# Optimization experiments

Hardware: AMD Instinct MI355X
Metric: run time of the kernel (lower is better)

The kernel has to match this reference:

```python
"""One inference step of a 4-layer hybrid decoder trunk for two request groups that share all weights.

Layer i uses token mixer (i mod 2): even layers use native sparse attention (NSA: compressed-block,
selected-block top-k with gathered blocks, sliding-window), odd layers use the Griffin RG-LRU recurrent block.
Every layer is then followed by a causal ConvFFN (gated GeLU MLP with a width-3 causal depthwise convolution
between the up-projection and the activation). Normalisation is DeepNorm post-LayerNorm
x <- LN(alpha*x + f(x)). After the channel mixer a Gemma-3n style per-layer input embedding is added:
x <- x + sigmoid(x W_gate) * (p[i] W_proj). No positional encoding is added to attention scores (NoPE).

Inputs
  x_prompt (BATCH, SEQ, D_MODEL)             positions 0..SEQ-1
  x_sample (DEC_BATCH, DEC_SEQ, D_MODEL)     positions PAST_LEN..PAST_LEN+DEC_SEQ-1
  cache_nsa_kv (N_ATTN_LAYERS, n_pool_pages, PAGE_SIZE, 4, KV_GROUPS, HEAD_DIM)
      paged past rows [k_cmp, v_cmp, k_sel, v_sel]
  cache_nsa_win (N_ATTN_LAYERS, DEC_BATCH, min(WINDOW, PAST_LEN), 2, KV_GROUPS, HEAD_DIM)  [k_win, v_win]
  state_rglru_h (N_REC_LAYERS, DEC_BATCH, D_RNN)
  state_rglru_conv (N_REC_LAYERS, DEC_BATCH, RG_CONV - 1, D_RNN)
  state_ffn_conv (DEPTH, DEC_BATCH, FFN_CONV - 1, 2 * D_FF)
  page_table (DEC_BATCH, PAST_LEN // PAGE_SIZE) int32
  p_prompt (DEPTH, BATCH, SEQ, D_PLE), p_sample (DEPTH, DEC_BATCH, DEC_SEQ, D_PLE)
  weights (see setup_inputs)

Returns the tuple
  (y_prompt (BATCH, SEQ, D_MODEL),
   y_sample (DEC_BATCH, DEC_SEQ, D_MODEL),
   kv_rows_prompt (N_ATTN_LAYERS, BATCH, SEQ, 4, KV_GROUPS, HEAD_DIM),
   kv_rows_sample (N_ATTN_LAYERS, DEC_BATCH, DEC_SEQ, 4, KV_GROUPS, HEAD_DIM),
   win_prompt (N_ATTN_LAYERS, BATCH, min(WINDOW, SEQ), 2, KV_GROUPS, HEAD_DIM),
   win_sample (N_ATTN_LAYERS, DEC_BATCH, min(WINDOW, PAST_LEN), 2, KV_GROUPS, HEAD_DIM),
   rglru_h_prompt (N_REC_LAYERS, BATCH, D_RNN), rglru_h_sample (N_REC_LAYERS, DEC_BATCH, D_RNN),
   rglru_conv_prompt (N_REC_LAYERS, BATCH, RG_CONV - 1, D_RNN),
   rglru_conv_sample (N_REC_LAYERS, DEC_BATCH, RG_CONV - 1, D_RNN),
   ffn_conv_prompt (DEPTH, BATCH, FFN_CONV - 1, 2 * D_FF),
   ffn_conv_sample (DEPTH, DEC_BATCH, FFN_CONV - 1, 2 * D_FF))
"""
import jax, jax.numpy as jnp
from jax import lax

D_MODEL = 1024
BATCH = 8
SEQ = 2048
DEPTH = 4
DEC_BATCH = 128
DEC_SEQ = 4
PAST_LEN = 2048
PAGE_SIZE = 128

N_MIXERS = 2
N_ATTN_LAYERS = (DEPTH + 1) // 2
N_REC_LAYERS = DEPTH // 2
N_HEADS = 16
HEAD_DIM = D_MODEL // N_HEADS
KV_GROUPS = 2
HEADS_PER_GROUP = N_HEADS // KV_GROUPS
CMP_BLOCK = 32
CMP_STRIDE = 16
CMP_HIDDEN = 256
SEL_BLOCK = 64
SEL_TOPK = 16
WINDOW = 512
Q_BLOCK = 64
NSA_Q_COLS = N_HEADS * HEAD_DIM
NSA_KV_COLS = 6 * KV_GROUPS * HEAD_DIM
NSA_IN_COLS = NSA_Q_COLS + NSA_KV_COLS + 3 * N_HEADS
ATTN_SCALE = HEAD_DIM ** -0.5
FORCE_SCORE = 1e6
NEG_INF = -1e30
D_RNN = D_MODEL
RG_BLOCKS = 4
RG_BLOCK_DIM = D_RNN // RG_BLOCKS
RG_CONV = 4
RG_C = 8.0
D_FF = 3 * D_MODEL
FFN_CONV = 3
D_PLE = 256
ALPHA = (2 * DEPTH) ** 0.25
BETA = (8 * DEPTH) ** -0.25
LN_EPS = 1e-5


def layer_norm(x, g, b):
    xf = x.astype(jnp.float32)
    mu = jnp.mean(xf, axis=-1, keepdims=True)
    var = jnp.mean(jnp.square(xf - mu), axis=-1, keepdims=True)
    y = (xf - mu) * lax.rsqrt(var + LN_EPS) * g.astype(jnp.float32) + b.astype(jnp.float32)
    return y.astype(x.dtype)


def masked_softmax(s, mask):
    s = jnp.where(mask, s, NEG_INF)
    m = jnp.max(s, axis=-1, keepdims=True)
    e = jnp.where(mask, jnp.exp(s - m), 0.0)
    return e / jnp.maximum(jnp.sum(e, axis=-1, keepdims=True), 1e-30)


def causal_dwconv(u, w, b, prev):
    K = w.shape[0]
    T = u.shape[1]
    ext = jnp.concatenate([prev.astype(u.dtype), u], axis=1)
    out = b + ext[:, 0:T] * w[0]
    for k in range(1, K):
        out = out + ext[:, k:k + T] * w[k]
    return out, ext[:, T:]


def nsa_project(x, w_in):
    B, T, _ = x.shape
    proj = x @ w_in
    q = proj[..., :NSA_Q_COLS].reshape(B, T, KV_GROUPS, HEADS_PER_GROUP, HEAD_DIM)
    kv = proj[..., NSA_Q_COLS:NSA_Q_COLS + NSA_KV_COLS].reshape(B, T, 6, KV_GROUPS, HEAD_DIM)
    gates = jax.nn.sigmoid(proj[..., NSA_Q_COLS + NSA_KV_COLS:]).reshape(B, T, KV_GROUPS, HEADS_PER_GROUP, 3)
    return q, kv, gates


def compress(rows, pe, w1, b1, w2):
    nc = (rows.shape[1] - CMP_BLOCK) // CMP_STRIDE + 1
    idx = jnp.arange(nc)[:, None] * CMP_STRIDE + jnp.arange(CMP_BLOCK)[None, :]
    blk = rows[:, idx] + pe[:, None, :]
    hid = jax.nn.gelu(jnp.einsum('bclgd,ldh->bcgh', blk, w1) + b1)
    return jnp.einsum('bcgh,hd->bcgd', hid, w2)


def nsa_keys(rows, cmp):
    pe, w1, b1, w2 = cmp
    B, Tk = rows.shape[:2]
    kc = compress(rows[:, :, 0], pe[0], w1[0], b1[0], w2[0])
    vc = compress(rows[:, :, 1], pe[1], w1[1], b1[1], w2[1])
    nc = kc.shape[1]
    c_start = jnp.arange(nc) * CMP_STRIDE
    c_end = c_start + (CMP_BLOCK - 1)
    ns = -(-Tk // SEL_BLOCK)
    b_start = jnp.arange(ns) * SEL_BLOCK
    overlap = ((c_start[:, None] < b_start[None, :] + SEL_BLOCK)
               & (c_end[:, None] >= b_start[None, :])).astype(jnp.float32)
    sel = jnp.pad(rows[:, :, 2:4], ((0, 0), (0, ns * SEL_BLOCK - Tk), (0, 0), (0, 0), (0, 0)))
    sel = sel.reshape(B, ns, SEL_BLOCK, 2, KV_GROUPS, HEAD_DIM).transpose(3, 0, 4, 1, 2, 5)
    return (kc, vc, c_end, sel[0], sel[1], overlap)


def nsa_attend(q, gates, q_pos, ctx, kw, vw, w_pos):
    kc, vc, c_end, ks, vs, overlap = ctx
    B, Q = q.shape[:2]
    ns = ks.shape[2]
    f32 = jnp.float32
    s_c = jnp.einsum('bqghd,bcgd->bghqc', q, kc).astype(f32) * ATTN_SCALE
    p_c = masked_softmax(s_c, c_end[None, :] <= q_pos[:, None])
    o_c = jnp.einsum('bghqc,bcgd->bqghd', p_c.astype(vc.dtype), vc)
    imp = jnp.einsum('bghqc,cn->bgqn', p_c, overlap)
    blk = jnp.arange(ns)[None, :]
    cur = (q_pos // SEL_BLOCK)[:, None]
    imp = jnp.where((blk == 0) | (blk == cur) | (blk == cur - 1), FORCE_SCORE, imp)
    imp = jnp.where(blk > cur, -1.0, imp)
    n_top = min(SEL_TOPK, ns)
    _, idx = lax.top_k(imp, n_top)
    bi = jnp.arange(B)[:, None, None, None]
    gi = jnp.arange(KV_GROUPS)[None, :, None, None]
    k_sel = ks[bi, gi, idx].reshape(B, KV_GROUPS, Q, n_top * SEL_BLOCK, HEAD_DIM)
    v_sel = vs[bi, gi, idx].reshape(B, KV_GROUPS, Q, n_top * SEL_BLOCK, HEAD_DIM)
    s_pos = (idx[..., None] * SEL_BLOCK + jnp.arange(SEL_BLOCK)).reshape(B, KV_GROUPS, Q, n_top * SEL_BLOCK)
    s_s = jnp.einsum('bqghd,bgqkd->bghqk', q, k_sel).astype(f32) * ATTN_SCALE
    p_s = masked_softmax(s_s, (s_pos <= q_pos[None, None, :, None])[:, :, None])
    o_s = jnp.einsum('bghqk,bgqkd->bqghd', p_s.astype(v_sel.dtype), v_sel)
    s_w = jnp.einsum('bqghd,bwgd->bghqw', q, kw).astype(f32) * ATTN_SCALE
    dist = q_pos[:, None] - w_pos[None, :]
    p_w = masked_softmax(s_w, (dist >= 0) & (dist <= WINDOW) & (w_pos[None, :] >= 0))
    o_w = jnp.einsum('bghqw,bwgd->bqghd', p_w.astype(vw.dtype), vw)
    g = gates.astype(o_c.dtype)
    return g[..., 0:1] * o_c + g[..., 1:2] * o_s + g[..., 2:3] * o_w


def nsa_prompt(x, w_in, w_out, cmp):
    B, T, _ = x.shape
    q, kv, gates = nsa_project(x, w_in)
    ctx = nsa_keys(kv[:, :, :4], cmp)
    kw_pad = jnp.pad(kv[:, :, 4:6], ((0, 0), (WINDOW, 0), (0, 0), (0, 0), (0, 0)))
    nb = T // Q_BLOCK
    qb = q.reshape(B, nb, Q_BLOCK, KV_GROUPS, HEADS_PER_GROUP, HEAD_DIM).swapaxes(0, 1)
    gb = gates.reshape(B, nb, Q_BLOCK, KV_GROUPS, HEADS_PER_GROUP, 3).swapaxes(0, 1)

    def block(args):
        qc, gc, c = args
        start = c * Q_BLOCK
        kwc = lax.dynamic_slice_in_dim(kw_pad, start, WINDOW + Q_BLOCK, axis=1)
        q_pos = start + jnp.arange(Q_BLOCK)
        w_pos = start - WINDOW + jnp.arange(WINDOW + Q_BLOCK)
        return nsa_attend(qc, gc, q_pos, ctx, kwc[:, :, 0], kwc[:, :, 1], w_pos)

    o = lax.map(block, (qb, gb, jnp.arange(nb)))
    o = o.swapaxes(0, 1).reshape(B, T, N_HEADS * HEAD_DIM)
    return o @ w_out, kv[:, :, :4], kv[:, T - min(WINDOW, T):, 4:6]


def nsa_sample(x, kv_pool, page_table, win_buf, w_in, w_out, cmp):
    B, S, _ = x.shape
    q, kv, gates = nsa_project(x, w_in)
    past = kv_pool[page_table]
    past = past.reshape(B, -1, 4, KV_GROUPS, HEAD_DIM)
    P = past.shape[1]
    rows = jnp.concatenate([past.astype(kv.dtype), kv[:, :, :4]], axis=1)
    ctx = nsa_keys(rows, cmp)
    Wb = win_buf.shape[1]
    kw = jnp.concatenate([win_buf.astype(kv.dtype), kv[:, :, 4:6]], axis=1)
    q_pos = P + jnp.arange(S)
    w_pos = P - Wb + jnp.arange(Wb + S)
    o = nsa_attend(q, gates, q_pos, ctx, kw[:, :, 0], kw[:, :, 1], w_pos)
    return o.reshape(B, S, N_HEADS * HEAD_DIM) @ w_out, kv[:, :, :4], kw[:, S:]


def rglru_scan(x, h0, ga_w, ga_b, gx_w, gx_b, lam):
    B, T, _ = x.shape
    f32 = jnp.float32
    xb = x.reshape(B, T, RG_BLOCKS, RG_BLOCK_DIM)
    r = jax.nn.sigmoid((jnp.einsum('btnc,ncd->btnd', xb, ga_w).reshape(B, T, D_RNN) + ga_b).astype(f32))
    i = jax.nn.sigmoid((jnp.einsum('btnc,ncd->btnd', xb, gx_w).reshape(B, T, D_RNN) + gx_b).astype(f32))
    log_a = -RG_C * r * jax.nn.softplus(-lam.astype(f32))
    a = jnp.exp(log_a)
    u = jnp.sqrt(-jnp.expm1(2.0 * log_a)) * i * x.astype(f32)

    def step(h, au):
        a_t, u_t = au
        h = a_t * h + u_t
        return h, h

    h_last, hs = lax.scan(step, h0.astype(f32), (a.swapaxes(0, 1), u.swapaxes(0, 1)))
    return hs.swapaxes(0, 1).astype(x.dtype), h_last.astype(h0.dtype)


def rglru_block(x, h0, conv_prev, w_in, conv_w, conv_b, ga_w, ga_b, gx_w, gx_b, lam, w_out):
    u = x @ w_in
    gate_br, rec_br = u[..., :D_RNN], u[..., D_RNN:]
    rec, conv_state = causal_dwconv(rec_br, conv_w, conv_b, conv_prev)
    h, h_last = rglru_scan(rec, h0, ga_w, ga_b, gx_w, gx_b, lam)
    return (h * jax.nn.gelu(gate_br)) @ w_out, h_last, conv_state


def conv_ffn(x, prev, w_up, conv_w, conv_b, w_down):
    u, state = causal_dwconv(x @ w_up, conv_w, conv_b, prev)
    return (jax.nn.gelu(u[..., :D_FF]) * u[..., D_FF:]) @ w_down, state


def layer_tail(x, mix, ffn_prev, p, ln_mg, ln_mb, ln_fg, ln_fb, w_up, conv_w, conv_b, w_down, w_proj, w_gate):
    h = layer_norm(ALPHA * x + mix, ln_mg, ln_mb)
    f, ffn_state = conv_ffn(h, ffn_prev, w_up, conv_w, conv_b, w_down)
    h = layer_norm(ALPHA * h + f, ln_fg, ln_fb)
    return h + jax.nn.sigmoid(h @ w_gate) * (p @ w_proj), ffn_state


def setup_inputs(seed: int = 0) -> dict:
    key = jax.random.key(seed)
    keys = iter(jax.random.split(key, 64))

    def nrm(shape, scale):
        return jax.random.normal(next(keys), shape, jnp.float32) * scale

    n_pages = PAST_LEN // PAGE_SIZE
    n_pool = (DEC_BATCH * n_pages * 5) // 4
    win_buf = min(WINDOW, PAST_LEN)
    A, R = N_ATTN_LAYERS, N_REC_LAYERS
    x_prompt = nrm((BATCH, SEQ, D_MODEL), 1.0)
    x_sample = nrm((DEC_BATCH, DEC_SEQ, D_MODEL), 1.0)
    cache_nsa_kv = nrm((A, n_pool, PAGE_SIZE, 4, KV_GROUPS, HEAD_DIM), 1.0)
    cache_nsa_win = nrm((A, DEC_BATCH, win_buf, 2, KV_GROUPS, HEAD_DIM), 1.0)
    state_rglru_h = nrm((R, DEC_BATCH, D_RNN), 0.5)
    state_rglru_conv = nrm((R, DEC_BATCH, RG_CONV - 1, D_RNN), 1.0)
    state_ffn_conv = nrm((DEPTH, DEC_BATCH, FFN_CONV - 1, 2 * D_FF), 1.0)
    page_table = jax.random.permutation(next(keys), n_pool)[:DEC_BATCH * n_pages]
    page_table = page_table.reshape(DEC_BATCH, n_pages).astype(jnp.int32)
    p_prompt = nrm((DEPTH, BATCH, SEQ, D_PLE), 1.0)
    p_sample = nrm((DEPTH, DEC_BATCH, DEC_SEQ, D_PLE), 1.0)
    u = jax.random.uniform(next(keys), (R, D_RNN), jnp.float32, 0.9, 0.999)
    s = u ** (1.0 / RG_C)
    rg_lambda = jnp.log(s) - jnp.log1p(-s)
    return {
        'x_prompt': x_prompt,
        'x_sample': x_sample,
        'cache_nsa_kv': cache_nsa_kv,
        'cache_nsa_win': cache_nsa_win,
        'state_rglru_h': state_rglru_h,
        'state_rglru_conv': state_rglru_conv,
        'state_ffn_conv': state_ffn_conv,
        'page_table': page_table,
        'p_prompt': p_prompt,
        'p_sample': p_sample,
        'nsa_w_in': nrm((A, D_MODEL, NSA_IN_COLS), D_MODEL ** -0.5),
        'nsa_w_out': nrm((A, N_HEADS * HEAD_DIM, D_MODEL), BETA * (N_HEADS * HEAD_DIM) ** -0.5),
        'nsa_cmp_pe': nrm((A, 2, CMP_BLOCK, HEAD_DIM), 0.1),
        'nsa_cmp_w1': nrm((A, 2, CMP_BLOCK, HEAD_DIM, CMP_HIDDEN), (CMP_BLOCK * HEAD_DIM) ** -0.5),
        'nsa_cmp_b1': nrm((A, 2, CMP_HIDDEN), 0.01),
        'nsa_cmp_w2': nrm((A, 2, CMP_HIDDEN, HEAD_DIM), CMP_HIDDEN ** -0.5),
        'rg_w_in': nrm((R, D_MODEL, 2 * D_RNN), D_MODEL ** -0.5),
        'rg_conv_w': nrm((R, RG_CONV, D_RNN), RG_CONV ** -0.5),
        'rg_conv_b': nrm((R, D_RNN), 0.01),
        'rg_gate_a_w': nrm((R, RG_BLOCKS, RG_BLOCK_DIM, RG_BLOCK_DIM), RG_BLOCK_DIM ** -0.5),
        'rg_gate_a_b': nrm((R, D_RNN), 0.01),
        'rg_gate_x_w': nrm((R, RG_BLOCKS, RG_BLOCK_DIM, RG_BLOCK_DIM), RG_BLOCK_DIM ** -0.5),
        'rg_gate_x_b': nrm((R, D_RNN), 0.01),
        'rg_lambda': rg_lambda,
        'rg_w_out': nrm((R, D_RNN, D_MODEL), BETA * D_RNN ** -0.5),
        'ffn_w_up': nrm((DEPTH, D_MODEL, 2 * D_FF), D_MODEL ** -0.5),
        'ffn_conv_w': nrm((DEPTH, FFN_CONV, 2 * D_FF), FFN_CONV ** -0.5),
        'ffn_conv_b': nrm((DEPTH, 2 * D_FF), 0.01),
        'ffn_w_down': nrm((DEPTH, D_FF, D_MODEL), BETA * D_FF ** -0.5),
        'ln_mix_g': 1.0 + nrm((DEPTH, D_MODEL), 0.05),
        'ln_mix_b': nrm((DEPTH, D_MODEL), 0.02),
        'ln_ffn_g': 1.0 + nrm((DEPTH, D_MODEL), 0.05),
        'ln_ffn_b': nrm((DEPTH, D_MODEL), 0.02),
        'ple_w_proj': nrm((DEPTH, D_PLE, D_MODEL), 0.5 * D_PLE ** -0.5),
        'ple_w_gate': nrm((DEPTH, D_MODEL, D_MODEL), D_MODEL ** -0.5),
    }


def reference(x_prompt, x_sample, cache_nsa_kv, cache_nsa_win, state_rglru_h, state_rglru_conv,
              state_ffn_conv, page_table, p_prompt, p_sample,
              nsa_w_in, nsa_w_out, nsa_cmp_pe, nsa_cmp_w1, nsa_cmp_b1, nsa_cmp_w2,
              rg_w_in, rg_conv_w, rg_conv_b, rg_gate_a_w, rg_gate_a_b, rg_gate_x_w, rg_gate_x_b,
              rg_lambda, rg_w_out,
              ffn_w_up, ffn_conv_w, ffn_conv_b, ffn_w_down,
              ln_mix_g, ln_mix_b, ln_ffn_g, ln_ffn_b, ple_w_proj, ple_w_gate):
    xp, xs = x_prompt, x_sample
    bp = xp.shape[0]
    kv_p, kv_s, win_p, win_s = [], [], [], []
    h_p, h_s, rc_p, rc_s = [], [], [], []
    fc_p, fc_s = [], []
    for i in range(DEPTH):
        j = i // N_MIXERS
        if i % N_MIXERS == 0:
            cmp = (nsa_cmp_pe[j], nsa_cmp_w1[j], nsa_cmp_b1[j], nsa_cmp_w2[j])
            mix_p, rows_p, wnd_p = nsa_prompt(xp, nsa_w_in[j], nsa_w_out[j], cmp)
            mix_s, rows_s, wnd_s = nsa_sample(xs, cache_nsa_kv[j], page_table, cache_nsa_win[j],
                                              nsa_w_in[j], nsa_w_out[j], cmp)
            kv_p.append(rows_p)
            kv_s.append(rows_s)
            win_p.append(wnd_p)
            win_s.append(wnd_s)
        else:
            rg = (rg_w_in[j], rg_conv_w[j], rg_conv_b[j], rg_gate_a_w[j], rg_gate_a_b[j],
                  rg_gate_x_w[j], rg_gate_x_b[j], rg_lambda[j], rg_w_out[j])
            h0 = jnp.zeros((bp, D_RNN), jnp.float32)
            c0 = jnp.zeros((bp, RG_CONV - 1, D_RNN), xp.dtype)
            mix_p, hl_p, cs_p = rglru_block(xp, h0, c0, *rg)
            mix_s, hl_s, cs_s = rglru_block(xs, state_rglru_h[j], state_rglru_conv[j], *rg)
            h_p.append(hl_p)
            h_s.append(hl_s)
            rc_p.append(cs_p)
            rc_s.append(cs_s)
        tail = (ln_mix_g[i], ln_mix_b[i], ln_ffn_g[i], ln_ffn_b[i], ffn_w_up[i], ffn_conv_w[i],
                ffn_conv_b[i], ffn_w_down[i], ple_w_proj[i], ple_w_gate[i])
        f0 = jnp.zeros((bp, FFN_CONV - 1, 2 * D_FF), xp.dtype)
        xp, fs_p = layer_tail(xp, mix_p, f0, p_prompt[i], *tail)
        xs, fs_s = layer_tail(xs, mix_s, state_ffn_conv[i], p_sample[i], *tail)
        fc_p.append(fs_p)
        fc_s.append(fs_s)
    return (xp, xs,
            jnp.stack(kv_p), jnp.stack(kv_s),
            jnp.stack(win_p), jnp.stack(win_s),
            jnp.stack(h_p), jnp.stack(h_s),
            jnp.stack(rc_p), jnp.stack(rc_s),
            jnp.stack(fc_p), jnp.stack(fc_s))
```

## Files before the change

kernel.hip:

```cpp
#include <hip/hip_runtime.h>
#include <cstdio>
#include <cstdint>

#ifndef MK_ONE_LAUNCH
#define MK_ONE_LAUNCH 1
#endif

#define LAS __attribute__((address_space(3)))
#define GAS __attribute__((address_space(1)))
typedef unsigned short bf16_t;
typedef short bf16x8 __attribute__((ext_vector_type(8)));
typedef short s16x4 __attribute__((ext_vector_type(4)));
typedef float f32x4 __attribute__((ext_vector_type(4)));
typedef float f32x2 __attribute__((ext_vector_type(2)));
typedef float f32x16 __attribute__((ext_vector_type(16)));
typedef unsigned u32x4 __attribute__((ext_vector_type(4)));
typedef unsigned u32x2 __attribute__((ext_vector_type(2)));

constexpr int D = 1024, BATCH = 8, SEQ = 2048, DEPTH = 4, DECB = 128, DECS = 4, PAST = 2048, PAGE = 128;
constexpr int MP = BATCH * SEQ, MS = DECB * DECS, MT = MP + MS;
constexpr int NPOOL = 2560, NPAGES = 16;
constexpr int DFF = 3072, DPLE = 256;
constexpr int NSA_N = 1840, NSA_NP = 2048;
constexpr float ALPHA = 1.6817928305074290f;
constexpr float LN_EPS = 1e-5f;
constexpr float QSCALE = 0.125f * 1.4426950408889634f;

constexpr size_t O_YP = 0;
constexpr size_t O_YS = O_YP + (size_t)MP * D;
constexpr size_t O_KVP = O_YS + (size_t)MS * D;
constexpr size_t O_KVS = O_KVP + (size_t)2 * MP * 512;
constexpr size_t O_WINP = O_KVS + (size_t)2 * MS * 512;
constexpr size_t O_WINS = O_WINP + (size_t)2 * BATCH * 512 * 256;
constexpr size_t O_HP = O_WINS + (size_t)2 * DECB * 512 * 256;
constexpr size_t O_HS = O_HP + (size_t)2 * BATCH * D;
constexpr size_t O_RCP = O_HS + (size_t)2 * DECB * D;
constexpr size_t O_RCS = O_RCP + (size_t)2 * BATCH * 3 * D;
constexpr size_t O_FCP = O_RCS + (size_t)2 * DECB * 3 * D;
constexpr size_t O_FCS = O_FCP + (size_t)4 * BATCH * 2 * 6144;
constexpr size_t O_END = O_FCS + (size_t)4 * DECB * 2 * 6144;
static_assert(O_END == 78053376, "output size");

constexpr size_t MiB = 1u << 20;
constexpr size_t WS_CTL = 0, CTL_ZERO_BYTES = 1 * MiB;
constexpr size_t WS_W_NSA_IN = 2 * MiB;
constexpr size_t WS_W_NSA_OUT = WS_W_NSA_IN + 8 * MiB;
constexpr size_t WS_W_CMP1 = WS_W_NSA_OUT + 4 * MiB;
constexpr size_t WS_W_CMP2 = WS_W_CMP1 + 4 * MiB;
constexpr size_t WS_W_RG_IN = WS_W_CMP2 + 1 * MiB;
constexpr size_t WS_W_RG_G = WS_W_RG_IN + 8 * MiB;
constexpr size_t WS_W_RG_OUT = WS_W_RG_G + 2 * MiB;
constexpr size_t WS_W_UP = WS_W_RG_OUT + 4 * MiB;
constexpr size_t WS_W_DOWN = WS_W_UP + 48 * MiB;
constexpr size_t WS_W_PROJ = WS_W_DOWN + 24 * MiB;
constexpr size_t WS_W_GATE = WS_W_PROJ + 2 * MiB;
constexpr size_t WS_B1PART = WS_W_GATE + 8 * MiB;
constexpr size_t WS_X32 = WS_B1PART + 1 * MiB;
constexpr size_t WS_XB = WS_X32 + 66 * MiB;
constexpr size_t WS_PB = WS_XB + 33 * MiB;
constexpr size_t WS_PP = WS_PB + 33 * MiB;
constexpr size_t WS_CS = WS_PP + 132 * MiB;
constexpr size_t WS_HIDS = WS_CS + 257 * MiB;
constexpr size_t WS_KCS = WS_HIDS + 64 * MiB;
constexpr size_t WS_QB = WS_KCS + 16 * MiB;
constexpr size_t WS_KV6 = WS_QB + 33 * MiB;
constexpr size_t WS_KVS = WS_KV6 + 25 * MiB;
constexpr size_t WS_G32 = WS_KVS + 1 * MiB;
constexpr size_t WS_HIDP = WS_G32 + 4 * MiB;
constexpr size_t WS_KCP = WS_HIDP + 2 * MiB;
constexpr size_t WS_OB = WS_KCP + 1 * MiB;
constexpr size_t WS_PRE = WS_OB + 33 * MiB;
constexpr size_t WS_H32 = WS_PRE + 66 * MiB;
constexpr size_t WS_HB = WS_H32 + 66 * MiB;
constexpr size_t WS_U = WS_HB + 33 * MiB;
constexpr size_t WS_ACT = WS_U + 198 * MiB;
constexpr size_t WS_GG = WS_ACT + 99 * MiB;
constexpr size_t WS_RECB = WS_GG + 33 * MiB;
constexpr size_t WS_REC = WS_RECB + 33 * MiB;
constexpr size_t WS_AA = WS_REC + 33 * MiB;
constexpr size_t WS_UU = WS_AA + 66 * MiB;
constexpr size_t WS_CA = WS_UU + 66 * MiB;
constexpr size_t WS_CH = WS_CA + 1 * MiB;
constexpr size_t WS_HG = WS_CH + 1 * MiB;
constexpr size_t WS_END = WS_HG + 33 * MiB;

constexpr int CW_BAR = 4096;

constexpr int RING_BYTES = 131072;
constexpr int LDSCTL_OFF = RING_BYTES, MISC_OFF = LDSCTL_OFF + 320;
constexpr int LDS_B1P_OFF = RING_BYTES + 1024;
constexpr int LDS_BYTES = 147456;
constexpr int NWAVES = 8;

__device__ __forceinline__ unsigned f2bf(float f) { unsigned u = __builtin_bit_cast(unsigned, f); return (u + 0x7fffu + ((u >> 16) & 1u)) >> 16; }
__device__ __forceinline__ unsigned pk2(float lo, float hi) { return f2bf(lo) | (f2bf(hi) << 16); }
__device__ __forceinline__ float bf2f(unsigned short h) { return __builtin_bit_cast(float, (unsigned)h << 16); }
__device__ __forceinline__ float bflo(unsigned w) { return __builtin_bit_cast(float, w << 16); }
__device__ __forceinline__ float bfhi(unsigned w) { return __builtin_bit_cast(float, w & 0xffff0000u); }
__device__ __forceinline__ float sigm(float x) { return 1.f / (1.f + __expf(-x)); }
__device__ __forceinline__ float gelu_t(float x) { const float u = 0.7978845608028654f * (x + 0.044715f * x * x * x); return x / (1.f + __expf(-2.f * u)); }
__device__ __forceinline__ float ex2(float x) { return __builtin_amdgcn_exp2f(x); }
#define LDS_WAIT() asm volatile("s_waitcnt lgkmcnt(0)" ::: "memory")
#define VM_WAIT() asm volatile("s_waitcnt vmcnt(0)" ::: "memory")

namespace pg8 {
constexpr int BM = 256, BK = 64, HALF = 128, HTB = HALF * BK * 2, STAGE_BYTES = 8 * HTB, NXCD = 8, WGM = 8;
__host__ __device__ __forceinline__ int lds_byte(int r, int c) { const int st = (r >> 4) * 2 + (c >> 5), rr = r & 15, cc = c & 31, ob = rr * 64 + cc * 2; return st * 1024 + (ob ^ (((ob >> 9) & 1) << 5)); }
__host__ __device__ __forceinline__ void stage_rc(int b, int& R, int& C) { const int st = b / 1024, sb = b % 1024, swz = sb ^ (((sb >> 9) & 1) << 5); R = (st >> 1) * 16 + swz / 64; C = (st & 1) * 32 + (swz % 64) / 2; }
__host__ __device__ __forceinline__ int perm32(int rho) { const int n = rho >> 4, i = rho & 15; return 8 * (i >> 2) + 4 * n + (i & 3); }

struct Unit { int pm, pn; long aoff, boff; };
struct Gemm { const bf16_t* A; const bf16_t* Bt; int lda, ldb, K; };

struct Sched {
    int nM, nN, nwg, G, c;
    long a_tile, b_tile;
    int a_pn_mul; long a_pn_bytes;
    int b_pm_mul; long b_pm_bytes;
    __device__ void init(int nM_, int nN_, int G_, int c_, int lda, int ldb) {
        nM = nM_; nN = nN_; nwg = nM * nN; G = G_; c = c_; a_tile = (long)BM * lda * 2; b_tile = (long)BM * ldb * 2;
        a_pn_mul = 0; a_pn_bytes = 0; b_pm_mul = 0; b_pm_bytes = 0; }
    __device__ static constexpr int rmul(int div) { return (65536 + div - 1) / div; }
    __device__ bool next(int i, Unit& u) const {
        const long L = (long)i * G + c; if (L >= nwg) return false;
        int wgid = (int)L; { const int q = nwg / NXCD, r = nwg % NXCD, xcd = wgid % NXCD, off = wgid / NXCD; wgid = (xcd < r ? xcd * (q + 1) : r * (q + 1) + (xcd - r) * q) + off; }
        const int nig = WGM * nN, gid = wgid / nig, fm = gid * WGM, gsz = (nM - fm) < WGM ? (nM - fm) : WGM;
        u.pm = fm + ((wgid % nig) % gsz); u.pn = (wgid % nig) / gsz;
        u.aoff = (long)u.pm * a_tile + (long)((u.pn * a_pn_mul) >> 16) * a_pn_bytes; u.boff = (long)u.pn * b_tile + (long)((u.pm * b_pm_mul) >> 16) * b_pm_bytes;
        return true; }
};

template <class Epi>
__device__ __forceinline__ void gemm_phase(LAS unsigned char* lds, const Gemm g, const Sched& S, const Epi& E) {
    int tid_ = threadIdx.x; asm volatile("" : "+v"(tid_));
    const int tid = tid_, wid = __builtin_amdgcn_readfirstlane(tid >> 6), lane = tid & 63, wr = wid >> 2, wc = wid & 3, fr = lane & 15, fq = lane >> 4;
    int K_ = g.K; asm volatile("" : "+s"(K_));
    const int K = K_, nt = K / BK;
    unsigned voffA, voffB;
    { int R, C; stage_rc(tid * 16, R, C); const int Rb = (R & ~31) + perm32(R & 31); voffA = (unsigned)(R * g.lda + C) * 2u; voffB = (unsigned)(Rb * g.ldb + C) * 2u; }
    const size_t piecevoffA = (size_t)64 * g.lda * 2, piecevoffB = (size_t)64 * g.ldb * 2;
    const size_t kstep = (size_t)(BK * 2);
    const size_t hstepA = (size_t)HALF * g.lda * 2, hstepB = (size_t)HALF * g.ldb * 2;
    const unsigned ldsw = (unsigned)wid * 1024u;
    const int aoff = lds_byte(wr * 64 + fr, fq * 8), boff = lds_byte(wc * 32 + fr, fq * 8);
#define PG8_SA(b, h) (((b) * 2 + (h)) * HTB)
#define PG8_SB(b, h) ((4 + (b) * 2 + (h)) * HTB)
#define PG8_STAGE_(bufoff, gbase, voff, piece) do { \
        __builtin_amdgcn_global_load_lds((const unsigned*)((const char*)(gbase) + (voff)), (LAS unsigned*)(lds + (bufoff) + ldsw), 16, 0, 0); \
        __builtin_amdgcn_global_load_lds((const unsigned*)((const char*)(gbase) + (piece) + (voff)), (LAS unsigned*)(lds + (bufoff) + ldsw + 8192), 16, 0, 0); } while (0)
#define PG8_STAGE(bufoff, gbase, voff) PG8_STAGE_(bufoff, gbase, voff, piece##voff)
#define PG8_LDA(dst, b, h) do { _Pragma("unroll") for (int m = 0; m < 4; ++m) _Pragma("unroll") for (int k = 0; k < 2; ++k) dst[m][k] = *(const LAS bf16x8*)(lds + PG8_SA(b, h) + aoff + m * 2048 + k * 1024); } while (0)
#define PG8_LDB(dst, b, h) do { _Pragma("unroll") for (int n = 0; n < 2; ++n) _Pragma("unroll") for (int k = 0; k < 2; ++k) dst[n][k] = *(const LAS bf16x8*)(lds + PG8_SB(b, h) + boff + n * 2048 + k * 1024); } while (0)
#define PG8_MMA(ai, bj, At, Bt) do { __builtin_amdgcn_s_setprio(1); _Pragma("unroll") for (int m = 0; m < 4; ++m) _Pragma("unroll") for (int n = 0; n < 2; ++n) _Pragma("unroll") for (int k = 0; k < 2; ++k) \
        acc[ai][bj][m][n] = __builtin_amdgcn_mfma_f32_16x16x32_bf16(Bt[n][k], At[m][k], acc[ai][bj][m][n], 0, 0, 0); __builtin_amdgcn_s_setprio(0); } while (0)
#define PG8_WAIT_V(n) asm volatile("s_waitcnt vmcnt(" #n ")" ::: "memory")
#define PG8_WAIT_L(n) asm volatile("s_waitcnt lgkmcnt(" #n ")" ::: "memory")
#define PG8_BAR __builtin_amdgcn_s_barrier()
#define PG8_SCHED __builtin_amdgcn_sched_barrier(0)
    Unit cur, nxt; int ui = 0;
    if (!S.next(0, cur)) return;
    f32x4 acc[2][2][4][2];
#pragma unroll
    for (int a = 0; a < 2; ++a)
#pragma unroll
        for (int b = 0; b < 2; ++b)
#pragma unroll
            for (int m = 0; m < 4; ++m)
#pragma unroll
                for (int n = 0; n < 2; ++n) acc[a][b][m][n] = (f32x4){0.f, 0.f, 0.f, 0.f};
    bf16x8 At[4][2], B0[2][2], B1[2][2];
    const char* cA = (const char*)g.A + cur.aoff; const char* cB = (const char*)g.Bt + cur.boff;
    PG8_STAGE(PG8_SB(0, 0), cB, voffB); PG8_STAGE(PG8_SB(0, 1), cB + hstepB, voffB); PG8_STAGE(PG8_SA(0, 0), cA, voffA); PG8_STAGE(PG8_SA(0, 1), cA + hstepA, voffA);
    if (wr == 1) PG8_BAR;
    PG8_WAIT_V(2); PG8_BAR;
    PG8_STAGE(PG8_SB(1, 0), cB + kstep, voffB); PG8_STAGE(PG8_SA(1, 0), cA + kstep, voffA); PG8_STAGE(PG8_SB(1, 1), cB + hstepB + kstep, voffB);
    PG8_WAIT_V(6); PG8_BAR;
    for (;;) {
        const bool has_next = S.next(ui + 1, nxt);
        const char* nA = has_next ? (const char*)g.A + nxt.aoff : cA; const char* nB = has_next ? (const char*)g.Bt + nxt.boff : cB;
        for (int t = 0; t < nt; t += 2) {
            const bool last = (t == nt - 2);
            const char* a1 = cA + (size_t)(t + 1) * kstep;
            const char* a2 = last ? nA : cA + (size_t)(t + 2) * kstep; const char* b2 = last ? nB : cB + (size_t)(t + 2) * kstep;
            const char* a3 = a2 + kstep; const char* b3 = b2 + kstep;
            PG8_LDB(B0, 0, 0); PG8_LDB(B1, 0, 1); PG8_SCHED; PG8_LDA(At, 0, 0); PG8_STAGE(PG8_SA(1, 1), a1 + hstepA, voffA);
            PG8_WAIT_V(8); PG8_WAIT_L(0); PG8_BAR; PG8_MMA(0, 0, At, B0); PG8_MMA(0, 1, At, B1); PG8_BAR; PG8_SCHED;
            PG8_LDA(At, 0, 1); PG8_STAGE(PG8_SB(0, 0), b2, voffB); PG8_STAGE(PG8_SB(0, 1), b2 + hstepB, voffB); PG8_STAGE(PG8_SA(0, 0), a2, voffA);
            PG8_WAIT_V(8); PG8_WAIT_L(0); PG8_BAR; PG8_MMA(1, 0, At, B0); PG8_MMA(1, 1, At, B1); PG8_BAR; PG8_SCHED;
            PG8_LDB(B0, 1, 0); PG8_LDB(B1, 1, 1); PG8_SCHED; PG8_LDA(At, 1, 0); PG8_STAGE(PG8_SA(0, 1), a2 + hstepA, voffA);
            PG8_WAIT_V(8); PG8_WAIT_L(0); PG8_BAR; PG8_MMA(0, 0, At, B0); PG8_MMA(0, 1, At, B1); PG8_BAR; PG8_SCHED;
            PG8_LDA(At, 1, 1); PG8_STAGE(PG8_SB(1, 0), b3, voffB); PG8_STAGE(PG8_SB(1, 1), b3 + hstepB, voffB); PG8_STAGE(PG8_SA(1, 0), a3, voffA);
            PG8_WAIT_V(8); PG8_WAIT_L(0); PG8_BAR; PG8_MMA(1, 0, At, B0); PG8_MMA(1, 1, At, B1); PG8_BAR; PG8_SCHED;
        }
        if (wr == 0) PG8_BAR;
        E(acc, cur, wr, wc, fr, fq);
        if (!has_next) break;
#pragma unroll
        for (int a = 0; a < 2; ++a)
#pragma unroll
            for (int b = 0; b < 2; ++b)
#pragma unroll
                for (int m = 0; m < 4; ++m)
#pragma unroll
                    for (int n = 0; n < 2; ++n) acc[a][b][m][n] = (f32x4){0.f, 0.f, 0.f, 0.f};
        cur = nxt; cA = nA; cB = nB; ++ui;
        if (wr == 1) PG8_BAR;
    }
    PG8_WAIT_V(0);
    PG8_BAR;
#undef PG8_SA
#undef PG8_SB
#undef PG8_STAGE
#undef PG8_STAGE_
#undef PG8_LDA
#undef PG8_LDB
#undef PG8_MMA
#undef PG8_WAIT_V
#undef PG8_WAIT_L
#undef PG8_BAR
#undef PG8_SCHED
}

__device__ __forceinline__ u32x4 pack8(const f32x4& v0, const f32x4& v1) { u32x4 w; w.x = pk2(v0[0], v0[1]); w.y = pk2(v0[2], v0[3]); w.z = pk2(v1[0], v1[1]); w.w = pk2(v1[2], v1[3]); return w; }
#define EPI_PIECES(...) \
    _Pragma("unroll") for (int ai = 0; ai < 2; ++ai) _Pragma("unroll") for (int m = 0; m < 4; ++m) { const int rowU = u.pm * BM + ai * HALF + m * 16; (void)rowU; \
        _Pragma("unroll") for (int bj = 0; bj < 2; ++bj) { const f32x4 v0 = acc[ai][bj][m][0], v1 = acc[ai][bj][m][1]; (void)v0; (void)v1; __VA_ARGS__ } \
        asm volatile("" ::: "memory"); }
#define ST_F32X8(ptr, a, b) do { *(f32x4*)(ptr) = (a); *(f32x4*)((ptr) + 16) = (b); } while (0)

template <bool BA> struct EpiBf16G {
    bf16_t* O; int ldc; const LAS float* bias; int bias_pm_shift;
    __device__ __forceinline__ void operator()(const f32x4 (&acc)[2][2][4][2], const Unit& u, int wr, int wc, int fr, int fq) const {
        const LAS float* bp0 = BA ? bias + (u.pm >> bias_pm_shift) * 256 + wc * 32 + 8 * fq : nullptr;
        const unsigned lo = (unsigned)(((wr * 64 + fr) * ldc + wc * 32 + 8 * fq) * 2);
        EPI_PIECES(
            char* op = (char*)O + ((size_t)rowU * ldc + u.pn * BM + bj * HALF) * 2;
            f32x4 a = v0; f32x4 b = v1;
            if (BA) { const LAS float* bp = bp0 + bj * HALF;
                _Pragma("unroll") for (int e = 0; e < 4; ++e) { a[e] = gelu_t(a[e] + bp[e]); b[e] = gelu_t(b[e] + bp[4 + e]); } }
            *(u32x4*)(op + lo) = pack8(a, b); )
    }
};

struct EpiNsaIn {
    bf16_t* QB; bf16_t* KV6; bf16_t* KVS; float* G32; float* out; int j;
    __device__ __forceinline__ void operator()(const f32x4 (&acc)[2][2][4][2], const Unit& u, int wr, int wc, int fr, int fq) const {
        const bool samp = u.pm >= MP / BM; const int rowL = wr * 64 + fr, colL = wc * 32 + 8 * fq;
        if (u.pn < 4) {
            const unsigned lo = (unsigned)((rowL * 1024 + colL) * 2);
            EPI_PIECES( char* op = (char*)QB + ((size_t)rowU * 1024 + u.pn * BM + bj * HALF) * 2; *(u32x4*)(op + lo) = pack8(v0 * QSCALE, v1 * QSCALE); )
        } else if (u.pn < 7) {
            const int gg = wc >> 1, d = (wc & 1) * 32 + 8 * fq;
            if (!samp) {
                const int b = u.pm >> 3; const bool wintail = (u.pm & 7) >= 6;
                const unsigned lo_kv = (unsigned)(((gg * 2048 + rowL) * 64 + d) * 2), lo_o = (unsigned)((rowL * 512 + colL) * 4), lo_w = (unsigned)((rowL * 256 + colL) * 4);
                EPI_PIECES(
                    const int kc0 = u.pn * BM + bj * HALF - 1024, comp = kc0 >> 7, tU = rowU & 2047;
                    char* kp = (char*)KV6 + ((size_t)((comp * 8 + b) * 2 * 2048 + tU) * 64) * 2; *(u32x4*)(kp + lo_kv) = pack8(v0, v1);
                    if (comp < 4) { char* op = (char*)(out + O_KVP) + ((size_t)((j * BATCH + b) * SEQ + tU) * 512 + kc0) * 4; ST_F32X8(op + lo_o, v0, v1); }
                    else if (wintail) { char* op = (char*)(out + O_WINP) + ((size_t)((j * BATCH + b) * 512 + (tU - (SEQ - 512))) * 256 + (kc0 - 512)) * 4; ST_F32X8(op + lo_w, v0, v1); } )
            } else {
                const unsigned lo_s = (unsigned)((rowL * 768 + colL) * 2), lo_o = (unsigned)((rowL * 512 + colL) * 4), lo_w = (unsigned)((((rowL >> 2) * 512 + (rowL & 3)) * 256 + colL) * 4);
                EPI_PIECES(
                    const int kc0 = u.pn * BM + bj * HALF - 1024, comp = kc0 >> 7, srU = rowU - MP;
                    char* sp = (char*)KVS + ((size_t)srU * 768 + kc0) * 2; *(u32x4*)(sp + lo_s) = pack8(v0, v1);
                    if (comp < 4) { char* op = (char*)(out + O_KVS) + ((size_t)(j * MS + srU) * 512 + kc0) * 4; ST_F32X8(op + lo_o, v0, v1); }
                    else { char* op = (char*)(out + O_WINS) + ((size_t)((j * DECB + (srU >> 2)) * 512 + 508) * 256 + (kc0 - 512)) * 4; ST_F32X8(op + lo_w, v0, v1); } )
            }
        } else {
            const unsigned lo = (unsigned)((rowL * 48 + colL) * 4);
            if (colL < 48) {
#pragma unroll
                for (int ai = 0; ai < 2; ++ai)
#pragma unroll
                    for (int m = 0; m < 4; ++m) { const int rowU = u.pm * BM + ai * HALF + m * 16; char* op = (char*)G32 + (size_t)rowU * 48 * 4;
                        f32x4 a = acc[ai][0][m][0], b = acc[ai][0][m][1];
#pragma unroll
                        for (int e = 0; e < 4; ++e) { a[e] = sigm(a[e]); b[e] = sigm(b[e]); }
                        ST_F32X8(op + lo, a, b); }
            }
        }
    }
};

struct EpiResid {
    const float* base; float* pre;
    __device__ __forceinline__ void operator()(const f32x4 (&acc)[2][2][4][2], const Unit& u, int wr, int wc, int fr, int fq) const {
        const unsigned lo = (unsigned)(((wr * 64 + fr) * D + wc * 32 + 8 * fq) * 4);
        EPI_PIECES(
            const size_t uo = ((size_t)rowU * D + u.pn * BM + bj * HALF) * 4; const char* bp = (const char*)base + uo; char* op = (char*)pre + uo;
            const f32x4 b0 = *(const f32x4*)(bp + lo), b1 = *(const f32x4*)(bp + lo + 16);
            ST_F32X8(op + lo, b0 * ALPHA + v0, b1 * ALPHA + v1); )
    }
};

struct EpiUp {
    bf16_t* U; float* out; int layer;
    __device__ __forceinline__ void operator()(const f32x4 (&acc)[2][2][4][2], const Unit& u, int wr, int wc, int fr, int fq) const {
        const bool samp = u.pm >= MP / BM; const int rowL = wr * 64 + fr, colL = wc * 32 + 8 * fq;
        const unsigned lo = (unsigned)((rowL * 6144 + colL) * 2);
        EPI_PIECES(
            const int ncU = bj * DFF + u.pn * 128;
            char* op = (char*)U + ((size_t)rowU * 6144 + ncU) * 2; *(u32x4*)(op + lo) = pack8(v0, v1);
            if (!samp) { if ((u.pm & 7) == 7 && ai == 1 && m == 3 && rowL >= 64 + 14) { const int b = u.pm >> 3, tt = rowL - (64 + 14);
                    float* o = out + O_FCP + ((size_t)(layer * BATCH + b) * 2 + tt) * 6144 + ncU + colL; ST_F32X8((char*)o, v0, v1); } }
            else { const int sr = rowU - MP + rowL, b = sr >> 2, s = sr & 3;
                if (s >= 2) { float* o = out + O_FCS + ((size_t)(layer * DECB + b) * 2 + (s - 2)) * 6144 + ncU + colL; ST_F32X8((char*)o, v0, v1); } } )
    }
};

struct EpiPle {
    const float* h2; const bf16_t* pp; float* x32; bf16_t* xb; float* out; int last;
    __device__ __forceinline__ void operator()(const f32x4 (&acc)[2][2][4][2], const Unit& u, int wr, int wc, int fr, int fq) const {
        const unsigned le = (unsigned)((wr * 64 + fr) * D + wc * 32 + 8 * fq);
        EPI_PIECES(
            const size_t ue = (size_t)rowU * D + u.pn * BM + bj * HALF;
            const char* hp = (const char*)h2 + ue * 4; const char* ppp = (const char*)pp + ue * 2;
            const f32x4 h0 = *(const f32x4*)(hp + le * 4), h1 = *(const f32x4*)(hp + le * 4 + 16); const u32x4 pw = *(const u32x4*)(ppp + le * 2);
            f32x4 r0; f32x4 r1;
            r0[0] = h0[0] + sigm(v0[0]) * bflo(pw.x); r0[1] = h0[1] + sigm(v0[1]) * bfhi(pw.x); r0[2] = h0[2] + sigm(v0[2]) * bflo(pw.y); r0[3] = h0[3] + sigm(v0[3]) * bfhi(pw.y);
            r1[0] = h1[0] + sigm(v1[0]) * bflo(pw.z); r1[1] = h1[1] + sigm(v1[1]) * bfhi(pw.z); r1[2] = h1[2] + sigm(v1[2]) * bflo(pw.w); r1[3] = h1[3] + sigm(v1[3]) * bfhi(pw.w);
            if (last) { char* op = (char*)(out + O_YP) + ue * 4; ST_F32X8(op + le * 4, r0, r1); }
            else { char* xp = (char*)x32 + ue * 4; ST_F32X8(xp + le * 4, r0, r1); char* bp = (char*)xb + ue * 2; *(u32x4*)(bp + le * 2) = pack8(r0, r1); } )
    }
};

struct EpiRgIn {
    bf16_t* GG; bf16_t* RECB; float* out; int j;
    __device__ __forceinline__ void operator()(const f32x4 (&acc)[2][2][4][2], const Unit& u, int wr, int wc, int fr, int fq) const {
        const bool samp = u.pm >= MP / BM; const int rowL = wr * 64 + fr, colL = wc * 32 + 8 * fq;
        const unsigned lo = (unsigned)((rowL * D + colL) * 2);
        if (u.pn < 4) {
            EPI_PIECES( char* op = (char*)GG + ((size_t)rowU * D + u.pn * BM + bj * HALF) * 2; f32x4 a = v0; f32x4 b = v1;
                _Pragma("unroll") for (int e = 0; e < 4; ++e) { a[e] = gelu_t(a[e]); b[e] = gelu_t(b[e]); }
                *(u32x4*)(op + lo) = pack8(a, b); )
        } else {
            EPI_PIECES(
                const int cU = (u.pn - 4) * BM + bj * HALF;
                char* op = (char*)RECB + ((size_t)rowU * D + cU) * 2; *(u32x4*)(op + lo) = pack8(v0, v1);
                if (!samp) { if ((u.pm & 7) == 7 && ai == 1 && m == 3 && rowL >= 64 + 13) { const int b = u.pm >> 3, tt = rowL - (64 + 13);
                        float* o = out + O_RCP + ((size_t)(j * BATCH + b) * 3 + tt) * D + cU + colL; ST_F32X8((char*)o, v0, v1); } }
                else { const int sr = rowU - MP + rowL, b = sr >> 2, s = sr & 3;
                    if (s >= 1) { float* o = out + O_RCS + ((size_t)(j * DECB + b) * 3 + (s - 1)) * D + cU + colL; ST_F32X8((char*)o, v0, v1); } } )
        }
    }
};

struct EpiRgGate {
    float* AA; float* UU;
    __device__ __forceinline__ void operator()(const f32x4 (&acc)[2][2][4][2], const Unit& u, int wr, int wc, int fr, int fq) const {
        const unsigned lo = (unsigned)(((wr * 64 + fr) * D + wc * 32 + 8 * fq) * 4); const int cU = (u.pn >> 1) * 256 + (u.pn & 1) * 128;
        EPI_PIECES( char* op = (char*)(bj ? UU : AA) + ((size_t)rowU * D + cU) * 4; ST_F32X8(op + lo, v0, v1); )
    }
};
}

#define XB_TMO      128
#define XB_XCNT(j)  (256  + 64 * (j))
#define XB_XSUB(j)  (1280 + 64 * (j))
#define XB_XGEN(j)  (2304 + 64 * (j))
#define XB_TOP      3328
#define XB_TOPGEN   3392
#define XCD_BAR_WORDS 3456
#define XB_SPIN_CAP (1u << 18)
__device__ __forceinline__ unsigned xb_ld(unsigned* p)              { return __hip_atomic_load(p, __ATOMIC_RELAXED, __HIP_MEMORY_SCOPE_AGENT); }
__device__ __forceinline__ unsigned xb_add(unsigned* p, unsigned v) { return __hip_atomic_fetch_add(p, v, __ATOMIC_RELAXED, __HIP_MEMORY_SCOPE_AGENT); }
__device__ __forceinline__ unsigned xb_xcc_id() { return (unsigned)__builtin_amdgcn_s_getreg((3 << 11) | 20) & 0xFu; }
#define XB_SPIN(cond, bar) do { unsigned _sp = 0; while (cond) { __builtin_amdgcn_s_sleep(1); \
    if ((++_sp & 255u) == 0u) { if (xb_ld(&(bar)[XB_TMO])) break; if (_sp > XB_SPIN_CAP) { atomicAdd(&(bar)[XB_TMO], 1u); break; } } } } while (0)
struct XcdBarrier { unsigned* bar; unsigned x; volatile LAS unsigned* st; };
__device__ __forceinline__ XcdBarrier xcd_barrier_post(unsigned* bar, volatile LAS unsigned* st) {
    XcdBarrier b; b.bar = bar; b.x = xb_xcc_id(); b.st = st;
    if (threadIdx.x == 0) (void)xb_add(&bar[XB_XCNT(b.x)], 1u);
    return b;
}
__device__ __forceinline__ void xcd_barrier_complete(unsigned* bar, unsigned x, unsigned& nloc, unsigned& nx) {
    const unsigned G = gridDim.x * gridDim.y * gridDim.z;
    unsigned sum, cnt, mine, sp = 0u;
    for (;;) {
        sum = 0u; cnt = 0u; mine = 0u;
#pragma unroll
        for (unsigned j = 0; j < 16; ++j) { const unsigned c = xb_ld(&bar[XB_XCNT(j)]); sum += c; cnt += (c > 0u) ? 1u : 0u; mine = (j == x) ? c : mine; }
        if (sum == G) break;
        __builtin_amdgcn_s_sleep(1);
        if ((++sp & 255u) == 0u) { if (xb_ld(&bar[XB_TMO])) break; if (sp > XB_SPIN_CAP) { atomicAdd(&bar[XB_TMO], 1u); break; } }
    }
    nloc = mine > 0u ? mine : 1u; nx = cnt > 0u ? cnt : 1u;
}
__device__ __forceinline__ void xcd_barrier(const XcdBarrier& b) {
    asm volatile("s_waitcnt vmcnt(0)" ::: "memory");
    __syncthreads();
    if (threadIdx.x == 0) {
        unsigned* bar = b.bar;
        __builtin_amdgcn_s_waitcnt(0);
        unsigned nloc = b.st[0], nx = b.st[1];
        if (nloc == 0u) { xcd_barrier_complete(bar, b.x, nloc, nx); b.st[0] = nloc; b.st[1] = nx; }
        const unsigned old = xb_add(&bar[XB_XSUB(b.x)], 1u);
        const unsigned gen = old / nloc;
        if (old + 1u == (gen + 1u) * nloc) {
            __builtin_amdgcn_fence(__ATOMIC_RELEASE, "agent");
            asm volatile("s_waitcnt vmcnt(0)" ::: "memory");
            const unsigned og = xb_add(&bar[XB_TOP], 1u);
            const unsigned tg = og / nx;
            if (og + 1u == (tg + 1u) * nx) xb_add(&bar[XB_TOPGEN], 1u);
            else XB_SPIN(xb_ld(&bar[XB_TOPGEN]) == tg, bar);
            __builtin_amdgcn_fence(__ATOMIC_ACQUIRE, "agent");
            xb_add(&bar[XB_XGEN(b.x)], 1u);
            asm volatile("s_waitcnt vmcnt(0)" ::: "memory");
        } else {
            XB_SPIN(xb_ld(&bar[XB_XGEN(b.x)]) == gen, bar);
            __builtin_amdgcn_fence(__ATOMIC_ACQUIRE, "agent");
            asm volatile("s_waitcnt vmcnt(0)" ::: "memory");
        }
    }
    __syncthreads();
}

struct Args { const void* in[35]; float* out; unsigned char* ws; int ph_lo, ph_hi; };
struct Frame {
    LAS unsigned char* lds; int tid, lane, wave, vcu, G;
    unsigned char* ws; float* out;
};
__device__ __forceinline__ float wave_sum(float v) {
#pragma unroll
    for (int o = 1; o < 64; o <<= 1) v += __shfl_xor(v, o);
    return v;
}

__device__ __forceinline__ const void* in_ptr(int k) {
    const void* const __attribute__((address_space(4)))* p = (const void* const __attribute__((address_space(4)))*)__builtin_amdgcn_kernarg_segment_ptr();
    asm volatile("" : "+s"(k));
    return p[k];
}
__device__ __forceinline__ void tr_item(const float* W, int ldw, int k0, int n_src0, int n_valid, bf16_t* WT, int ldt, int dst_row0, LAS float* scr, int lane) {
#pragma unroll 8
    for (int i = 0; i < 32; ++i) { const int kk = 2 * i + (lane >> 5), nn = lane & 31; scr[kk * 33 + nn] = (nn < n_valid) ? W[(size_t)(k0 + kk) * ldw + n_src0 + nn] : 0.f; }
    LDS_WAIT(); asm volatile("" ::: "memory");
    const int c = lane & 7;
#pragma unroll
    for (int jj = 0; jj < 4; ++jj) { const int n = (lane >> 3) + 8 * jj; const LAS float* s = scr + (8 * c) * 33 + n;
        u32x4 o; o.x = pk2(s[0 * 33], s[1 * 33]); o.y = pk2(s[2 * 33], s[3 * 33]); o.z = pk2(s[4 * 33], s[5 * 33]); o.w = pk2(s[6 * 33], s[7 * 33]);
        *(u32x4*)(WT + (size_t)(dst_row0 + n) * ldt + k0 + 8 * c) = o; }
    LDS_WAIT(); asm volatile("" ::: "memory");
}

__device__ __forceinline__ void p0_prologue(Frame& F) {
    unsigned char* ws = F.ws;
    LAS float* scr = (LAS float*)(F.lds + F.wave * 16384);
    const int gw = F.vcu * NWAVES + F.wave, NGW = F.G * NWAVES, lane = F.lane;
    constexpr int I_NSA_IN = 16 * 64, I_SQ = 16 * 32, I_CMP1 = 32 * 8, I_CMP2 = 4 * 2, I_RG_IN = 16 * 64, I_RG_G = 4 * 8, I_UP = 16 * 192, I_DOWN = 48 * 32, I_PROJ = 4 * 32;
    constexpr int NITEMS = 2 * I_NSA_IN + 2 * I_SQ + 4 * I_CMP1 + 4 * I_CMP2 + 2 * I_RG_IN + 16 * I_RG_G + 2 * I_SQ + 4 * I_UP + 4 * I_DOWN + 4 * I_PROJ + 4 * I_SQ;
    for (int it = gw; it < NITEMS; it += NGW) {
        int r = it;
        if (r < 2 * I_NSA_IN) { const int j = r / I_NSA_IN, q = r % I_NSA_IN, kb = q / 64, nb = q % 64; const int nv = NSA_N - 32 * nb;
            tr_item((const float*)in_ptr(10) + (size_t)j * 1024 * NSA_N, NSA_N, 64 * kb, 32 * nb, nv < 0 ? 0 : (nv > 32 ? 32 : nv), (bf16_t*)(ws + WS_W_NSA_IN) + (size_t)j * NSA_NP * 1024, 1024, 32 * nb, scr, lane); continue; } r -= 2 * I_NSA_IN;
        if (r < 2 * I_SQ) { const int j = r / I_SQ, q = r % I_SQ, kb = q / 32, nb = q % 32;
            tr_item((const float*)in_ptr(11) + (size_t)j * 1024 * 1024, 1024, 64 * kb, 32 * nb, 32, (bf16_t*)(ws + WS_W_NSA_OUT) + (size_t)j * 1024 * 1024, 1024, 32 * nb, scr, lane); continue; } r -= 2 * I_SQ;
        if (r < 4 * I_CMP1) { const int mt = r / I_CMP1, q = r % I_CMP1, kb = q / 8, nb = q % 8;
            tr_item((const float*)in_ptr(13) + (size_t)mt * 2048 * 256, 256, 64 * kb, 32 * nb, 32, (bf16_t*)(ws + WS_W_CMP1) + (size_t)mt * 256 * 2048, 2048, 32 * nb, scr, lane); continue; } r -= 4 * I_CMP1;
        if (r < 4 * I_CMP2) { const int mt = r / I_CMP2, q = r % I_CMP2, kb = q / 2, nb = q % 2;
            tr_item((const float*)in_ptr(15) + (size_t)mt * 256 * 64, 64, 64 * kb, 32 * nb, 32, (bf16_t*)(ws + WS_W_CMP2) + (size_t)mt * 64 * 256, 256, 32 * nb, scr, lane); continue; } r -= 4 * I_CMP2;
        if (r < 2 * I_RG_IN) { const int j = r / I_RG_IN, q = r % I_RG_IN, kb = q / 64, nb = q % 64;
            tr_item((const float*)in_ptr(16) + (size_t)j * 1024 * 2048, 2048, 64 * kb, 32 * nb, 32, (bf16_t*)(ws + WS_W_RG_IN) + (size_t)j * 2048 * 1024, 1024, 32 * nb, scr, lane); continue; } r -= 2 * I_RG_IN;
        if (r < 16 * I_RG_G) { const int mt = r / I_RG_G, q = r % I_RG_G, kb = q / 8, nt = q % 8; const int j = mt >> 3, src = (mt >> 2) & 1, nb = mt & 3;
            const float* W = (const float*)in_ptr(src ? 21 : 19) + (size_t)(j * 4 + nb) * 256 * 256;
            tr_item(W, 256, 64 * kb, 32 * nt, 32, (bf16_t*)(ws + WS_W_RG_G) + (size_t)j * 8 * 256 * 256, 256, (nb * 2 + nt / 4) * 256 + src * 128 + (nt % 4) * 32, scr, lane); continue; } r -= 16 * I_RG_G;
        if (r < 2 * I_SQ) { const int j = r / I_SQ, q = r % I_SQ, kb = q / 32, nb = q % 32;
            tr_item((const float*)in_ptr(24) + (size_t)j * 1024 * 1024, 1024, 64 * kb, 32 * nb, 32, (bf16_t*)(ws + WS_W_RG_OUT) + (size_t)j * 1024 * 1024, 1024, 32 * nb, scr, lane); continue; } r -= 2 * I_SQ;
        if (r < 4 * I_UP) { const int i = r / I_UP, q = r % I_UP, kb = q / 192, nt = q % 192; const int n0 = 32 * nt, half = n0 / DFF, within = n0 % DFF;
            tr_item((const float*)in_ptr(25) + (size_t)i * 1024 * 6144, 6144, 64 * kb, n0, 32, (bf16_t*)(ws + WS_W_UP) + (size_t)i * 6144 * 1024, 1024, (within / 128) * 256 + half * 128 + (within % 128), scr, lane); continue; } r -= 4 * I_UP;
        if (r < 4 * I_DOWN) { const int i = r / I_DOWN, q = r % I_DOWN, kb = q / 32, nb = q % 32;
            tr_item((const float*)in_ptr(28) + (size_t)i * 3072 * 1024, 1024, 64 * kb, 32 * nb, 32, (bf16_t*)(ws + WS_W_DOWN) + (size_t)i * 1024 * 3072, 3072, 32 * nb, scr, lane); continue; } r -= 4 * I_DOWN;
        if (r < 4 * I_PROJ) { const int i = r / I_PROJ, q = r % I_PROJ, kb = q / 32, nb = q % 32;
            tr_item((const float*)in_ptr(33) + (size_t)i * 256 * 1024, 1024, 64 * kb, 32 * nb, 32, (bf16_t*)(ws + WS_W_PROJ) + (size_t)i * 1024 * 256, 256, 32 * nb, scr, lane); continue; } r -= 4 * I_PROJ;
        { const int i = r / I_SQ, q = r % I_SQ, kb = q / 32, nb = q % 32;
            tr_item((const float*)in_ptr(34) + (size_t)i * 1024 * 1024, 1024, 64 * kb, 32 * nb, 32, (bf16_t*)(ws + WS_W_GATE) + (size_t)i * 1024 * 1024, 1024, 32 * nb, scr, lane); }
    }
    for (int m = gw; m < MT; m += NGW) {
        const float* src = (m < MP) ? (const float*)in_ptr(0) + (size_t)m * D : (const float*)in_ptr(1) + (size_t)(m - MP) * D;
        float* x32 = (float*)(ws + WS_X32) + (size_t)m * D; bf16_t* xb = (bf16_t*)(ws + WS_XB) + (size_t)m * D;
#pragma unroll
        for (int jj = 0; jj < 4; ++jj) { const f32x4 v = *((const f32x4*)src + lane + 64 * jj); *((f32x4*)x32 + lane + 64 * jj) = v;
            u32x2 w; w.x = pk2(v[0], v[1]); w.y = pk2(v[2], v[3]); *((u32x2*)xb + lane + 64 * jj) = w; }
    }
    for (int rr = gw; rr < 4 * MT; rr += NGW) { const int i = rr / MT, m = rr % MT;
        const float* src = (m < MP) ? (const float*)in_ptr(8) + ((size_t)i * MP + m) * DPLE : (const float*)in_ptr(9) + ((size_t)i * MS + (m - MP)) * DPLE;
        const f32x4 v = *((const f32x4*)src + lane); u32x2 w; w.x = pk2(v[0], v[1]); w.y = pk2(v[2], v[3]);
        *((u32x2*)((bf16_t*)(ws + WS_PB) + (size_t)rr * DPLE) + lane) = w; }
    { const int* pt = (const int*)in_ptr(7); const float* ckv = (const float*)in_ptr(2); bf16_t* cs = (bf16_t*)(ws + WS_CS);
      const int kv = lane >> 5, gg = (lane >> 4) & 1, c4 = lane & 15;
      for (int rr = gw; rr < 2 * DECB * PAST; rr += NGW) { const int layer = rr / (DECB * PAST), q = rr % (DECB * PAST), b = q / PAST, t = q % PAST;
          const int page = pt[b * NPAGES + (t >> 7)];
          const f32x4 v = *((const f32x4*)(ckv + ((size_t)(layer * NPOOL + page) * PAGE + (t & 127)) * 512) + lane);
          u32x2 w; w.x = pk2(v[0], v[1]); w.y = pk2(v[2], v[3]);
          *(u32x2*)(cs + ((size_t)(((layer * 2 + kv) * DECB + b) * 2 + gg) * PAST + t) * 64 + c4 * 4) = w; } }
    for (int it = gw; it < 4 * 4 * 32; it += NGW) { const int mt = it >> 7, hc = (it >> 5) & 3, sl = it & 31; const int h = hc * 64 + lane;
        const float* pe = (const float*)in_ptr(12) + (size_t)mt * 2048; const float* w1 = (const float*)in_ptr(13) + (size_t)mt * 2048 * 256;
        float s = 0.f;
#pragma unroll 8
        for (int k = 0; k < 64; ++k) { const int kk = sl * 64 + k; s += pe[kk] * w1[(size_t)kk * 256 + h]; }
        ((float*)(ws + WS_B1PART))[(mt * 32 + sl) * 256 + h] = s; }
    { const f32x4* src = (const f32x4*)in_ptr(3); f32x4* dst = (f32x4*)(F.out + O_WINS);
      const size_t per = (size_t)508 * 64, tot = (size_t)2 * DECB * per;
      for (size_t e = (size_t)gw * 64 + lane; e < tot; e += (size_t)NGW * 64) { const size_t jb = e / per, q = e % per; dst[jb * (512 * 64) + q] = src[jb * (512 * 64) + 4 * 64 + q]; } }
}

__device__ __forceinline__ void load_b1p(Frame& F) {
    LAS float* tb = (LAS float*)(F.lds + LDS_B1P_OFF); const float* part = (const float*)(F.ws + WS_B1PART);
    for (int o = F.tid; o < 1024; o += 512) { const int mt = o >> 8, h = o & 255; float s = ((const float*)in_ptr(14))[o];
        for (int sl = 0; sl < 32; ++sl) s += part[(mt * 32 + sl) * 256 + h];
        tb[o] = s; }
    __syncthreads();
}

__device__ __forceinline__ void cmp_stage2(Frame& F, const bf16_t* hid, const bf16_t* w2t_base, int rows_per_mat, int nrows, bf16_t* outp) {
    const int gw = F.vcu * NWAVES + F.wave, NGW = F.G * NWAVES, lane = F.lane, r32 = lane & 31, hi = lane >> 5;
    for (int task = gw; task < nrows / 32; task += NGW) { const int R0 = task * 32; const bf16_t* w2t = w2t_base + (size_t)(R0 / rows_per_mat) * 64 * 256;
        f32x16 o0 = {0}, o1 = {0};
#pragma unroll 4
        for (int ks = 0; ks < 16; ++ks) {
            const bf16x8 hf = *(const bf16x8*)(hid + (size_t)(R0 + r32) * 256 + 16 * ks + 8 * hi);
            const bf16x8 w0 = *(const bf16x8*)(w2t + (size_t)r32 * 256 + 16 * ks + 8 * hi), w1 = *(const bf16x8*)(w2t + (size_t)(32 + r32) * 256 + 16 * ks + 8 * hi);
            o0 = __builtin_amdgcn_mfma_f32_32x32x16_bf16(w0, hf, o0, 0, 0, 0); o1 = __builtin_amdgcn_mfma_f32_32x32x16_bf16(w1, hf, o1, 0, 0, 0); }
        bf16_t* op = outp + (size_t)(R0 + r32) * 64;
#pragma unroll
        for (int k4 = 0; k4 < 4; ++k4) { u32x2 w; w.x = pk2(o0[4 * k4], o0[4 * k4 + 1]); w.y = pk2(o0[4 * k4 + 2], o0[4 * k4 + 3]); *(u32x2*)(op + 8 * k4 + 4 * hi) = w;
            u32x2 w2; w2.x = pk2(o1[4 * k4], o1[4 * k4 + 1]); w2.y = pk2(o1[4 * k4 + 2], o1[4 * k4 + 3]); *(u32x2*)(op + 32 + 8 * k4 + 4 * hi) = w2; } }
}

__device__ __forceinline__ void ln_phase(Frame& F, const float* pre, const float* g, const float* bta, float* h32, bf16_t* hb) {
    const int gw = F.vcu * NWAVES + F.wave, NGW = F.G * NWAVES, lane = F.lane;
    f32x4 gv[4], bv[4];
#pragma unroll
    for (int jj = 0; jj < 4; ++jj) { gv[jj] = *((const f32x4*)g + lane + 64 * jj); bv[jj] = *((const f32x4*)bta + lane + 64 * jj); }
    for (int m = gw; m < MT; m += NGW) {
        const f32x4* xr = (const f32x4*)(pre + (size_t)m * D) + lane; f32x4 v[4]; float s = 0.f;
#pragma unroll
        for (int jj = 0; jj < 4; ++jj) { v[jj] = xr[64 * jj]; s += (v[jj][0] + v[jj][1]) + (v[jj][2] + v[jj][3]); }
        const float mean = wave_sum(s) * (1.f / D); float s2 = 0.f;
#pragma unroll
        for (int jj = 0; jj < 4; ++jj) { v[jj] = v[jj] - mean; s2 += (v[jj][0] * v[jj][0] + v[jj][1] * v[jj][1]) + (v[jj][2] * v[jj][2] + v[jj][3] * v[jj][3]); }
        const float rstd = 1.f / sqrtf(wave_sum(s2) * (1.f / D) + LN_EPS);
#pragma unroll
        for (int jj = 0; jj < 4; ++jj) { const f32x4 y = v[jj] * rstd * gv[jj] + bv[jj]; *((f32x4*)(h32 + (size_t)m * D) + lane + 64 * jj) = y;
            u32x2 w; w.x = pk2(y[0], y[1]); w.y = pk2(y[2], y[3]); *((u32x2*)(hb + (size_t)m * D) + lane + 64 * jj) = w; }
    }
}

__device__ __forceinline__ void unpack8(const u32x4& w, float (&f)[8]) { f[0] = bflo(w.x); f[1] = bfhi(w.x); f[2] = bflo(w.y); f[3] = bfhi(w.y); f[4] = bflo(w.z); f[5] = bfhi(w.z); f[6] = bflo(w.w); f[7] = bfhi(w.w); }

__device__ __forceinline__ void ffn_conv_phase(Frame& F, const bf16_t* U, const float* cw, const float* cb, const float* state  , bf16_t* ACT) {
    const int gt = F.vcu * 512 + F.tid, NT = F.G * 512;
    constexpr int CG = DFF / 8;
    constexpr int NPI = (MP / 16) * CG;
    constexpr int NSI = DECB * CG;
    for (int it = gt; it < NPI + NSI; it += NT) {
        const bool samp = it >= NPI; const int q = samp ? it - NPI : it; const int cg = q % CG, rc = q / CG, c = cg * 8;
        float w[2][3][8], bb[2][8];
#pragma unroll
        for (int h = 0; h < 2; ++h) {
#pragma unroll
            for (int k = 0; k < 3; ++k) { const f32x4 a = *(const f32x4*)(cw + (size_t)k * 6144 + h * DFF + c), b = *(const f32x4*)(cw + (size_t)k * 6144 + h * DFF + c + 4);
#pragma unroll
                for (int e = 0; e < 4; ++e) { w[h][k][e] = a[e]; w[h][k][4 + e] = b[e]; } }
            const f32x4 a = *(const f32x4*)(cb + h * DFF + c), b = *(const f32x4*)(cb + h * DFF + c + 4);
#pragma unroll
            for (int e = 0; e < 4; ++e) { bb[h][e] = a[e]; bb[h][4 + e] = b[e]; } }
        float p2[2][8], p1[2][8];
        int row0, nrows;
        if (!samp) { row0 = rc * 16; nrows = 16; const int t0 = row0 & 2047;
#pragma unroll
            for (int h = 0; h < 2; ++h) {
                if (t0 == 0) {
#pragma unroll
                    for (int e = 0; e < 8; ++e) { p2[h][e] = 0.f; p1[h][e] = 0.f; } }
                else { unpack8(*(const u32x4*)(U + (size_t)(row0 - 2) * 6144 + h * DFF + c), p2[h]); unpack8(*(const u32x4*)(U + (size_t)(row0 - 1) * 6144 + h * DFF + c), p1[h]); } } }
        else { row0 = MP + rc * 4; nrows = 4;
#pragma unroll
            for (int h = 0; h < 2; ++h) { const float* s0 = state + ((size_t)rc * 2 + 0) * 6144 + h * DFF + c; const float* s1 = state + ((size_t)rc * 2 + 1) * 6144 + h * DFF + c;
#pragma unroll
                for (int e = 0; e < 8; ++e) { p2[h][e] = s0[e]; p1[h][e] = s1[e]; } } }
        for (int r = 0; r < nrows; ++r) {
            float cur[2][8], res[8];
            unpack8(*(const u32x4*)(U + (size_t)(row0 + r) * 6144 + c), cur[0]); unpack8(*(const u32x4*)(U + (size_t)(row0 + r) * 6144 + DFF + c), cur[1]);
#pragma unroll
            for (int e = 0; e < 8; ++e) {
                const float ua = bb[0][e] + p2[0][e] * w[0][0][e] + p1[0][e] * w[0][1][e] + cur[0][e] * w[0][2][e];
                const float ub = bb[1][e] + p2[1][e] * w[1][0][e] + p1[1][e] * w[1][1][e] + cur[1][e] * w[1][2][e];
                res[e] = gelu_t(ua) * ub; p2[0][e] = p1[0][e]; p1[0][e] = cur[0][e]; p2[1][e] = p1[1][e]; p1[1][e] = cur[1][e]; }
            u32x4 o; o.x = pk2(res[0], res[1]); o.y = pk2(res[2], res[3]); o.z = pk2(res[4], res[5]); o.w = pk2(res[6], res[7]);
            *(u32x4*)(ACT + (size_t)(row0 + r) * DFF + c) = o; }
    }
}

__device__ __forceinline__ void rg_conv_phase(Frame& F, const bf16_t* RECB, const float* cw  , const float* cb, const float* state  , bf16_t* REC) {
    const int gt = F.vcu * 512 + F.tid, NT = F.G * 512;
    constexpr int CG = D / 8; constexpr int NPI = (MP / 16) * CG, NSI = DECB * CG;
    for (int it = gt; it < NPI + NSI; it += NT) {
        const bool samp = it >= NPI; const int q = samp ? it - NPI : it; const int cg = q % CG, rc = q / CG, c = cg * 8;
        float w[4][8], bb[8];
#pragma unroll
        for (int k = 0; k < 4; ++k) {
#pragma unroll
            for (int e = 0; e < 8; ++e) w[k][e] = cw[k * D + c + e]; }
#pragma unroll
        for (int e = 0; e < 8; ++e) bb[e] = cb[c + e];
        float p3[8], p2[8], p1[8]; int row0, nrows;
        if (!samp) { row0 = rc * 16; nrows = 16; const int t0 = row0 & 2047;
            if (t0 == 0) {
#pragma unroll
                for (int e = 0; e < 8; ++e) { p3[e] = 0.f; p2[e] = 0.f; p1[e] = 0.f; } }
            else { unpack8(*(const u32x4*)(RECB + (size_t)(row0 - 3) * D + c), p3); unpack8(*(const u32x4*)(RECB + (size_t)(row0 - 2) * D + c), p2); unpack8(*(const u32x4*)(RECB + (size_t)(row0 - 1) * D + c), p1); } }
        else { row0 = MP + rc * 4; nrows = 4;
#pragma unroll
            for (int e = 0; e < 8; ++e) { p3[e] = state[((size_t)rc * 3 + 0) * D + c + e]; p2[e] = state[((size_t)rc * 3 + 1) * D + c + e]; p1[e] = state[((size_t)rc * 3 + 2) * D + c + e]; } }
        for (int r = 0; r < nrows; ++r) {
            float cur[8], res[8]; unpack8(*(const u32x4*)(RECB + (size_t)(row0 + r) * D + c), cur);
#pragma unroll
            for (int e = 0; e < 8; ++e) { res[e] = bb[e] + p3[e] * w[0][e] + p2[e] * w[1][e] + p1[e] * w[2][e] + cur[e] * w[3][e]; p3[e] = p2[e]; p2[e] = p1[e]; p1[e] = cur[e]; }
            u32x4 o; o.x = pk2(res[0], res[1]); o.y = pk2(res[2], res[3]); o.z = pk2(res[4], res[5]); o.w = pk2(res[6], res[7]);
            *(u32x4*)(REC + (size_t)(row0 + r) * D + c) = o; }
    }
}

struct RgCoef { float gab, gxb, sp; };
__device__ __forceinline__ RgCoef rg_coef(const float* ga_b, const float* gx_b, const float* lam, int c) { RgCoef k; k.gab = ga_b[c]; k.gxb = gx_b[c]; k.sp = -8.f * log1pf(__expf(-lam[c])); return k; }
__device__ __forceinline__ void rg_au(const RgCoef& k, float pa, float px, float rec, float& a, float& u) {
    const float r = sigm(pa + k.gab), ig = sigm(px + k.gxb), la = k.sp * r; a = __expf(la); u = sqrtf(-expm1f(2.f * la)) * ig * rec; }
__device__ __forceinline__ void scan1_phase(Frame& F, const float* AA, const float* UU, const bf16_t* REC, const float* ga_b, const float* gx_b, const float* lam, float* CA, float* CH) {
    for (int it = F.vcu; it < BATCH * 32 * 2; it += F.G) { const int bc = it >> 1, c = (it & 1) * 512 + F.tid; const int b = bc >> 5, ch = bc & 31;
        const RgCoef k = rg_coef(ga_b, gx_b, lam, c);
        const size_t r0 = (size_t)b * SEQ + ch * 64; float a = 1.f, h = 0.f;
#pragma unroll 4
        for (int t = 0; t < 64; ++t) { float at, ut; rg_au(k, AA[(r0 + t) * D + c], UU[(r0 + t) * D + c], bf2f(REC[(r0 + t) * D + c]), at, ut); h = at * h + ut; a *= at; }
        CA[(size_t)bc * D + c] = a; CH[(size_t)bc * D + c] = h; }
}
__device__ __forceinline__ void scan2_phase(Frame& F, const float* AA, const float* UU, const bf16_t* REC, const float* ga_b, const float* gx_b, const float* lam, const float* CA, const float* CH, const bf16_t* GG, bf16_t* HG, const float* h0s  , float* out, int j) {
    constexpr int NPI = BATCH * 32 * 2, NSI = DECB * 2;
    for (int it = F.vcu; it < NPI + NSI; it += F.G) {
        if (it < NPI) { const int bc = it >> 1, c = (it & 1) * 512 + F.tid; const int b = bc >> 5, ch = bc & 31;
            const RgCoef k = rg_coef(ga_b, gx_b, lam, c);
            float h = 0.f;
            for (int kk = 0; kk < ch; ++kk) h = CA[(size_t)(b * 32 + kk) * D + c] * h + CH[(size_t)(b * 32 + kk) * D + c];
            const size_t r0 = (size_t)b * SEQ + ch * 64;
#pragma unroll 4
            for (int t = 0; t < 64; ++t) { float at, ut; rg_au(k, AA[(r0 + t) * D + c], UU[(r0 + t) * D + c], bf2f(REC[(r0 + t) * D + c]), at, ut); h = at * h + ut;
                HG[(r0 + t) * D + c] = (bf16_t)f2bf(h * bf2f(GG[(r0 + t) * D + c])); }
            if (ch == 31) out[O_HP + (size_t)(j * BATCH + b) * D + c] = h; }
        else { const int q = it - NPI, b = q >> 1, c = (q & 1) * 512 + F.tid; float h = h0s[(size_t)b * D + c];
            const RgCoef k = rg_coef(ga_b, gx_b, lam, c);
#pragma unroll
            for (int s = 0; s < 4; ++s) { const size_t r = (size_t)MP + b * 4 + s; float at, ut; rg_au(k, AA[r * D + c], UU[r * D + c], bf2f(REC[r * D + c]), at, ut); h = at * h + ut; HG[r * D + c] = (bf16_t)f2bf(h * bf2f(GG[r * D + c])); }
            out[O_HS + (size_t)(j * DECB + b) * D + c] = h; }
    }
}

namespace att {
__device__ __forceinline__ int crow(int r, int hi) { return (r & 3) + 8 * (r >> 2) + 4 * hi; }
__device__ __forceinline__ int koff(int key, int c16) { return key * 128 + ((c16 ^ ((key >> 1) & 7)) << 4); }
__device__ __forceinline__ int voff8(int key, int c8) { return key * 128 + ((c8 ^ (((key >> 1) & 1) << 3)) << 3); }
__device__ __forceinline__ float pmax(float v) { auto rr = __builtin_amdgcn_permlane32_swap(__float_as_uint(v), __float_as_uint(v), false, false); return fmaxf(__uint_as_float(rr[0]), __uint_as_float(rr[1])); }
__device__ __forceinline__ float psum(float v) { auto rr = __builtin_amdgcn_permlane32_swap(__float_as_uint(v), __float_as_uint(v), false, false); return __uint_as_float(rr[0]) + __uint_as_float(rr[1]); }
__device__ __forceinline__ float pother(float v, int hi) { auto rr = __builtin_amdgcn_permlane32_swap(__float_as_uint(v), __float_as_uint(v), false, false); return hi ? __uint_as_float(rr[0]) : __uint_as_float(rr[1]); }
typedef short v4i16_t __attribute__((ext_vector_type(4)));
__device__ __forceinline__ s16x4 vtr(const LAS unsigned char* p) { return __builtin_bit_cast(s16x4, __builtin_amdgcn_ds_read_tr16_b64_v4i16((LAS v4i16_t*)p)); }

__device__ __forceinline__ f32x16 s_tile(const LAS unsigned char* Kt, int key0, const bf16x8 (&qf)[4], int lane) {
    const int kq = lane & 31, hi = lane >> 5; f32x16 s = {0};
#pragma unroll
    for (int ks = 0; ks < 4; ++ks) { const bf16x8 kf = *(const LAS bf16x8*)(Kt + koff(key0 + kq, 2 * ks + hi)); s = __builtin_amdgcn_mfma_f32_32x32x16_bf16(kf, qf[ks], s, 0, 0, 0); }
    return s;
}
__device__ __forceinline__ void pv_tile(const LAS unsigned char* Vt, int key0, const f32x16& p, f32x16 (&o)[2], int lane) {
    const int hi = lane >> 5, gI = (lane >> 4) & 1, l15 = lane & 15, qp = l15 >> 2, pp = l15 & 3;
    unsigned pk[8];
#pragma unroll
    for (int i = 0; i < 8; ++i) pk[i] = pk2(p[2 * i], p[2 * i + 1]);
#pragma unroll
    for (int st = 0; st < 2; ++st) { const u32x4 pw = {pk[4 * st], pk[4 * st + 1], pk[4 * st + 2], pk[4 * st + 3]}; const bf16x8 pb = __builtin_bit_cast(bf16x8, pw);
#pragma unroll
        for (int dt = 0; dt < 2; ++dt) { const int c8 = 8 * dt + 4 * gI + pp, k1 = key0 + 16 * st + 4 * hi + qp;
            const s16x4 lo = vtr(Vt + voff8(k1, c8)), h4 = vtr(Vt + voff8(k1 + 8, c8));
            const bf16x8 vf = {lo[0], lo[1], lo[2], lo[3], h4[0], h4[1], h4[2], h4[3]};
            o[dt] = __builtin_amdgcn_mfma_f32_32x32x16_bf16(vf, pb, o[dt], 0, 0, 0); } }
}
template <class VF>
__device__ __forceinline__ void flash32(const LAS unsigned char* Kt, const LAS unsigned char* Vt, int key0, const bf16x8 (&qf)[4], float& m, float& l, f32x16 (&o)[2], int lane, VF valid) {
    f32x16 s = s_tile(Kt, key0, qf, lane); const int hi = lane >> 5;
    float tm = -1e30f;
#pragma unroll
    for (int r = 0; r < 16; ++r) { const bool v = valid(crow(r, hi)); s[r] = v ? s[r] : -1e30f; tm = fmaxf(tm, s[r]); }
    tm = pmax(tm);
    const float mn = fmaxf(m, tm), f = ex2(m - mn); m = mn;
    float ps = 0.f;
#pragma unroll
    for (int r = 0; r < 16; ++r) { const float p = s[r] > -1e29f ? ex2(s[r] - mn) : 0.f; s[r] = p; ps += p; }
    l = l * f + ps;
#pragma unroll
    for (int r = 0; r < 16; ++r) { o[0][r] *= f; o[1][r] *= f; }
    pv_tile(Vt, key0, s, o, lane);
}

constexpr int P_KT0 = 0, P_VT0 = 8192, P_KT1 = 16384, P_VT1 = 24576, P_KC = 32768, P_VC = 49152, P_IMP = 65536, P_IMPS = 98304, P_SELM = 102400;

__device__ __forceinline__ void stage_kv64(LAS unsigned char* Kt, LAS unsigned char* Vt, const u32x4& rk, const u32x4& rv, int tid) {
    const int key = tid >> 3, c16 = tid & 7;
    *(LAS u32x4*)(Kt + koff(key, c16)) = rk; *(LAS u32x4*)(Vt + key * 128 + ((c16 ^ (((key >> 1) & 1) << 2)) << 4)) = rv;
}

__device__ __forceinline__ void nsa_prompt_item(LAS unsigned char* lds, int b, int qblk, int g, const bf16_t* QB, const bf16_t* KV6, const bf16_t* KCP, const float* G32, bf16_t* OB) {
    int tid_ = threadIdx.x; asm volatile("" : "+v"(tid_));
    const int tid = tid_, lane = tid & 63, w = __builtin_amdgcn_readfirstlane(tid >> 6), q = lane & 31, hi = lane >> 5;
    const int t0 = 32 * qblk, t = t0 + q, cur = qblk >> 1, head = 8 * g + w; const size_t m = (size_t)b * SEQ + t;
#pragma unroll
    for (int i = 0; i < 2; ++i) { const int idx = tid + 512 * i, key = idx >> 3, c16 = idx & 7;
        const u32x4 kk = *(const u32x4*)(KCP + ((size_t)((0 * 16 + b * 2 + g) * 128 + key)) * 64 + c16 * 8), vv = *(const u32x4*)(KCP + ((size_t)((1 * 16 + b * 2 + g) * 128 + key)) * 64 + c16 * 8);
        *(LAS u32x4*)(lds + P_KC + koff(key, c16)) = kk; *(LAS u32x4*)(lds + P_VC + key * 128 + ((c16 ^ (((key >> 1) & 1) << 2)) << 4)) = vv; }
    bf16x8 qf[4];
#pragma unroll
    for (int ks = 0; ks < 4; ++ks) qf[ks] = *(const bf16x8*)(QB + m * 1024 + head * 64 + 16 * ks + 8 * hi);
    const float g0 = G32[m * 48 + g * 24 + w * 3 + 0], g1 = G32[m * 48 + g * 24 + w * 3 + 1], g2 = G32[m * 48 + g * 24 + w * 3 + 2];
    __syncthreads();
    f32x16 otot[2];
    {
        f32x16 s[4]; float mx = -1e30f;
#pragma unroll
        for (int tl = 0; tl < 4; ++tl) { s[tl] = s_tile(lds + P_KC, 32 * tl, qf, lane);
#pragma unroll
            for (int r = 0; r < 16; ++r) { const int c = 32 * tl + crow(r, hi); const bool v = (16 * c + 31 <= t); s[tl][r] = v ? s[tl][r] : -1e30f; mx = fmaxf(mx, s[tl][r]); } }
        mx = pmax(mx); float sum = 0.f;
#pragma unroll
        for (int tl = 0; tl < 4; ++tl)
#pragma unroll
            for (int r = 0; r < 16; ++r) { const float e = s[tl][r] > -1e29f ? ex2(s[tl][r] - mx) : 0.f; s[tl][r] = e; sum += e; }
        sum = psum(sum); const float inv = 1.f / fmaxf(sum, 1e-30f);
        float G[16], lastv[16];
#pragma unroll
        for (int tl = 0; tl < 4; ++tl)
#pragma unroll
            for (int k = 0; k < 4; ++k) { float a = 0.f;
#pragma unroll
                for (int i = 0; i < 4; ++i) { s[tl][4 * k + i] *= inv; a += s[tl][4 * k + i]; }
                G[4 * tl + k] = a; lastv[4 * tl + k] = s[tl][4 * k + 3]; }
        float oth[16];
#pragma unroll
        for (int i = 0; i < 16; ++i) oth[i] = pother(lastv[i], hi);
        LAS float* imp = (LAS float*)(lds + P_IMP) + (w * 32 + q) * 32;
#pragma unroll
        for (int i = 0; i < 16; ++i) { const int tl = i >> 2, k = i & 3; const int n = 2 * k + hi + 8 * tl;
            const float prev = hi ? oth[i] : (i ? oth[i - 1] : 0.f); imp[n] = G[i] + prev; }
        f32x16 oc[2] = {{0}, {0}};
#pragma unroll
        for (int tl = 0; tl < 4; ++tl) pv_tile(lds + P_VC, 32 * tl, s[tl], oc, lane);
        otot[0] = oc[0] * g0; otot[1] = oc[1] * g0;
    }
    __syncthreads();
    {
        const int qq = lane >> 4, n2 = lane & 15, qs = 4 * w + qq;
        LAS float* imps = (LAS float*)(lds + P_IMPS) + qs * 32; float val[2];
#pragma unroll
        for (int e = 0; e < 2; ++e) { const int n = n2 + 16 * e; float v = 0.f;
#pragma unroll
            for (int ww = 0; ww < 8; ++ww) v += ((LAS float*)(lds + P_IMP))[(ww * 32 + qs) * 32 + n];
            if (n == 0 || n == cur || n == cur - 1) v = 1e6f;
            if (n > cur) v = -1.f;
            val[e] = v; imps[n] = v; }
        LDS_WAIT(); asm volatile("" ::: "memory");
        int rank0 = 0, rank1 = 0;
        for (int np = 0; np < 32; ++np) { const float vp = imps[np];
            rank0 += (vp > val[0] || (vp == val[0] && np < n2)) ? 1 : 0; rank1 += (vp > val[1] || (vp == val[1] && np < n2 + 16)) ? 1 : 0; }
        const unsigned long long b0 = __ballot(rank0 < 16), b1 = __ballot(rank1 < 16);
        const unsigned mask = (unsigned)((b0 >> (16 * qq)) & 0xffffull) | ((unsigned)((b1 >> (16 * qq)) & 0xffffull) << 16);
        if (n2 == 0) ((LAS unsigned*)(lds + P_SELM))[qs] = mask;
    }
    __syncthreads();
    const unsigned mymask = ((LAS unsigned*)(lds + P_SELM))[q];
    unsigned um = mymask;
#pragma unroll
    for (int o = 1; o < 32; o <<= 1) um |= (unsigned)__shfl_xor((int)um, o);
    um = (unsigned)__builtin_amdgcn_readfirstlane((int)um);
    const bf16_t* Ksel = KV6 + ((size_t)((2 * 8 + b) * 2 + g) * 2048) * 64; const bf16_t* Vsel = KV6 + ((size_t)((3 * 8 + b) * 2 + g) * 2048) * 64;
    const bf16_t* Kwin = KV6 + ((size_t)((4 * 8 + b) * 2 + g) * 2048) * 64; const bf16_t* Vwin = KV6 + ((size_t)((5 * 8 + b) * 2 + g) * 2048) * 64;
    const int ldoff = (tid >> 3) * 64 + (tid & 7) * 8;
    {
        unsigned rem = um & (cur == 31 ? 0xffffffffu : ((1u << (cur + 1)) - 1u));
        float mm = -1e30f, ll = 0.f; f32x16 o[2] = {{0}, {0}};
        int n = __builtin_ctz(rem); rem &= rem - 1;
        u32x4 rk = *(const u32x4*)(Ksel + (size_t)n * 4096 + ldoff), rv = *(const u32x4*)(Vsel + (size_t)n * 4096 + ldoff);
        int buf = 0;
        for (;;) {
            LAS unsigned char* Kt = lds + (buf ? P_KT1 : P_KT0); LAS unsigned char* Vt = lds + (buf ? P_VT1 : P_VT0);
            stage_kv64(Kt, Vt, rk, rv, tid);
            __syncthreads();
            const int nn = rem ? __builtin_ctz(rem) : -1;
            if (nn >= 0) { rem &= rem - 1; rk = *(const u32x4*)(Ksel + (size_t)nn * 4096 + ldoff); rv = *(const u32x4*)(Vsel + (size_t)nn * 4096 + ldoff); }
            const bool selq = (mymask >> n) & 1u;
#pragma unroll
            for (int hf = 0; hf < 2; ++hf) { const int kb = 64 * n + 32 * hf;
                flash32(Kt, Vt, 32 * hf, qf, mm, ll, o, lane, [&](int kk) { return selq && (kb + kk <= t); }); }
            if (nn < 0) break;
            n = nn; buf ^= 1;
        }
        ll = psum(ll); const float sc = g1 / fmaxf(ll, 1e-30f);
        otot[0] += o[0] * sc; otot[1] += o[1] * sc;
    }
    __syncthreads();
    {
        const int nlo = cur - 8 < 0 ? 0 : cur - 8;
        float mm = -1e30f, ll = 0.f; f32x16 o[2] = {{0}, {0}};
        u32x4 rk = *(const u32x4*)(Kwin + (size_t)nlo * 4096 + ldoff), rv = *(const u32x4*)(Vwin + (size_t)nlo * 4096 + ldoff);
        int buf = 0;
        for (int n = nlo; n <= cur; ++n) {
            LAS unsigned char* Kt = lds + (buf ? P_KT1 : P_KT0); LAS unsigned char* Vt = lds + (buf ? P_VT1 : P_VT0);
            stage_kv64(Kt, Vt, rk, rv, tid);
            __syncthreads();
            if (n < cur) { rk = *(const u32x4*)(Kwin + (size_t)(n + 1) * 4096 + ldoff); rv = *(const u32x4*)(Vwin + (size_t)(n + 1) * 4096 + ldoff); }
#pragma unroll
            for (int hf = 0; hf < 2; ++hf) { const int kb = 64 * n + 32 * hf;
                flash32(Kt, Vt, 32 * hf, qf, mm, ll, o, lane, [&](int kk) { const int key = kb + kk; return key <= t && key >= t - 512; }); }
            buf ^= 1;
        }
        ll = psum(ll); const float sc = g2 / fmaxf(ll, 1e-30f);
        otot[0] += o[0] * sc; otot[1] += o[1] * sc;
    }
    bf16_t* op = OB + m * 1024 + head * 64;
#pragma unroll
    for (int dt = 0; dt < 2; ++dt)
#pragma unroll
        for (int k4 = 0; k4 < 4; ++k4) { u32x2 wv; wv.x = pk2(otot[dt][4 * k4], otot[dt][4 * k4 + 1]); wv.y = pk2(otot[dt][4 * k4 + 2], otot[dt][4 * k4 + 3]);
            *(u32x2*)(op + 32 * dt + 8 * k4 + 4 * hi) = wv; }
    __syncthreads();
}

constexpr int S_TILE = 0  , S_OBUF = 0  , S_KC = 65536, S_VC = 81920, S_PBUF = 98304  ,
              S_MST = 114688  , S_LST = 115712, S_IMPS = 116736  , S_SELF = 117376  ;

__device__ __forceinline__ void s_write_partial(LAS unsigned char* lds, int w, int lane, float mm, float ll, const f32x16 (&o)[2]) {
    const int j = lane & 31, hi = lane >> 5;
    if (hi == 0) { ((LAS float*)(lds + S_MST))[w * 32 + j] = mm; ((LAS float*)(lds + S_LST))[w * 32 + j] = ll; }
    LAS float* ob = (LAS float*)(lds + S_OBUF) + w * 2048;
#pragma unroll
    for (int dt = 0; dt < 2; ++dt)
#pragma unroll
        for (int r = 0; r < 16; ++r) ob[(32 * dt + crow(r, hi)) * 32 + j] = o[dt][r];
}
__device__ __forceinline__ void s_merge(LAS unsigned char* lds, int nw, int tid, float gate, float (&acc)[4]) {
    const int j = tid & 31; const LAS float* ms = (const LAS float*)(lds + S_MST); const LAS float* ls = (const LAS float*)(lds + S_LST);
    float M = -1e30f;
    for (int w = 0; w < nw; ++w) M = fmaxf(M, ms[w * 32 + j]);
    float L = 0.f, wt[8];
    for (int w = 0; w < 8; ++w) { wt[w] = (w < nw) ? ex2(ms[w * 32 + j] - M) : 0.f; if (w < nw) L += ls[w * 32 + j] * wt[w]; }
    const float sc = gate / fmaxf(L, 1e-30f);
#pragma unroll
    for (int i = 0; i < 4; ++i) { const int d = (tid >> 5) + 16 * i; float v = 0.f;
        for (int w = 0; w < nw; ++w) v += ((const LAS float*)(lds + S_OBUF))[w * 2048 + d * 32 + j] * wt[w];
        acc[i] += v * sc; }
}
__device__ __forceinline__ void s_load_half_f32(LAS unsigned char* Kt, LAS unsigned char* Vt, const float* ksrc, const float* vsrc, size_t rstride, int nvalid, int lane) {
    const int kr = lane >> 4, c = lane & 15;
#pragma unroll
    for (int i = 0; i < 8; ++i) { const int key = 4 * i + kr; f32x4 kv = {0.f, 0.f, 0.f, 0.f}, vv = {0.f, 0.f, 0.f, 0.f};
        if (key < nvalid) { kv = *(const f32x4*)(ksrc + (size_t)key * rstride + 4 * c); vv = *(const f32x4*)(vsrc + (size_t)key * rstride + 4 * c); }
        u32x2 kw; kw.x = pk2(kv[0], kv[1]); kw.y = pk2(kv[2], kv[3]); u32x2 vw; vw.x = pk2(vv[0], vv[1]); vw.y = pk2(vv[2], vv[3]);
        *(LAS u32x2*)(Kt + koff(key, c >> 1) + 8 * (c & 1)) = kw; *(LAS u32x2*)(Vt + voff8(key, c)) = vw; }
}
__device__ __forceinline__ void s_load_rows_bf16(LAS unsigned char* Kt, LAS unsigned char* Vt, int key0, const bf16_t* ksrc, const bf16_t* vsrc, size_t rstride, int nvalid, int lane) {
    const int kr = lane >> 4, c = lane & 15;
    for (int i = 0; i < 8; ++i) { const int kk = 4 * i + kr; if (kk >= nvalid) break;
        const u32x2 kw = *(const u32x2*)(ksrc + (size_t)kk * rstride + 4 * c), vw = *(const u32x2*)(vsrc + (size_t)kk * rstride + 4 * c);
        *(LAS u32x2*)(Kt + koff(key0 + kk, c >> 1) + 8 * (c & 1)) = kw; *(LAS u32x2*)(Vt + voff8(key0 + kk, c)) = vw; }
}

__device__ __forceinline__ void nsa_sample_item(LAS unsigned char* lds, int b, int g, int layer, const bf16_t* QB, const bf16_t* KVS, const bf16_t* KCS, const float* G32,
                                                const float* ckv, const float* cwin, const int* pt, bf16_t* OB) {
    int tid_ = threadIdx.x; asm volatile("" : "+v"(tid_));
    const int tid = tid_, lane = tid & 63, w = __builtin_amdgcn_readfirstlane(tid >> 6), j = lane & 31, hi = lane >> 5, qy = j >> 3, hh = j & 7;
    const size_t ms = (size_t)MP + 4 * b + qy; const int head = 8 * g + hh;
#pragma unroll
    for (int i = 0; i < 2; ++i) { const int idx = tid + 512 * i, key = idx >> 3, c16 = idx & 7;
        const u32x4 kk = *(const u32x4*)(KCS + ((size_t)((((layer * 2 + 0) * DECB + b) * 2 + g) * 128 + key)) * 64 + c16 * 8), vv = *(const u32x4*)(KCS + ((size_t)((((layer * 2 + 1) * DECB + b) * 2 + g) * 128 + key)) * 64 + c16 * 8);
        *(LAS u32x4*)(lds + S_KC + koff(key, c16)) = kk; *(LAS u32x4*)(lds + S_VC + key * 128 + ((c16 ^ (((key >> 1) & 1) << 2)) << 4)) = vv; }
    bf16x8 qf[4];
#pragma unroll
    for (int ks = 0; ks < 4; ++ks) qf[ks] = *(const bf16x8*)(QB + ms * 1024 + head * 64 + 16 * ks + 8 * hi);
    const float g0 = G32[ms * 48 + g * 24 + hh * 3 + 0], g1 = G32[ms * 48 + g * 24 + hh * 3 + 1], g2 = G32[ms * 48 + g * 24 + hh * 3 + 2];
    float acc[4] = {0.f, 0.f, 0.f, 0.f};
    __syncthreads();
    if (w < 4) {
        f32x16 s = s_tile(lds + S_KC, 32 * w, qf, lane); float mx = -1e30f;
#pragma unroll
        for (int r = 0; r < 16; ++r) { const int c = 32 * w + crow(r, hi); s[r] = (c < 127) ? s[r] : -1e30f; mx = fmaxf(mx, s[r]); }
        mx = pmax(mx); float sum = 0.f;
#pragma unroll
        for (int r = 0; r < 16; ++r) { const float e = s[r] > -1e29f ? ex2(s[r] - mx) : 0.f; s[r] = e; sum += e; ((LAS float*)(lds + S_PBUF))[(32 * w + crow(r, hi)) * 32 + j] = e; }
        sum = psum(sum);
        f32x16 o[2] = {{0}, {0}}; pv_tile(lds + S_VC, 32 * w, s, o, lane);
        s_write_partial(lds, w, lane, mx, sum, o);
    }
    __syncthreads();
    s_merge(lds, 4, tid, g0, acc);
    if (tid < 132) { const int q4 = tid / 33, n = tid % 33; float v = 0.f;
        const LAS float* msb = (const LAS float*)(lds + S_MST); const LAS float* lsb = (const LAS float*)(lds + S_LST);
        for (int h8 = 0; h8 < 8; ++h8) { const int jj = 8 * q4 + h8; float M = -1e30f;
            for (int ww = 0; ww < 4; ++ww) M = fmaxf(M, msb[ww * 32 + jj]);
            float L = 0.f; for (int ww = 0; ww < 4; ++ww) L += lsb[ww * 32 + jj] * ex2(msb[ww * 32 + jj] - M);
            float a = 0.f;
            for (int c = 4 * n - 1; c <= 4 * n + 3; ++c) if (c >= 0 && c < 127) a += ((const LAS float*)(lds + S_PBUF))[c * 32 + jj] * ex2(msb[(c >> 5) * 32 + jj] - M);
            v += a / fmaxf(L, 1e-30f); }
        if (n == 0 || n == 32 || n == 31) v = 1e6f;
        ((LAS float*)(lds + S_IMPS))[q4 * 33 + n] = v; }
    __syncthreads();
    if (tid < 132) { const int q4 = tid / 33, n = tid % 33; const float v = ((const LAS float*)(lds + S_IMPS))[q4 * 33 + n]; int rank = 0;
        for (int np = 0; np < 33; ++np) { const float vp = ((const LAS float*)(lds + S_IMPS))[q4 * 33 + np]; rank += (vp > v || (vp == v && np < n)) ? 1 : 0; }
        ((LAS unsigned*)(lds + S_SELF))[q4 * 33 + n] = rank < 16 ? 1u : 0u; }
    __syncthreads();
    unsigned long long mymask = 0ull, um = 0ull;
    for (int n = 0; n < 33; ++n) { const LAS unsigned* sf = (const LAS unsigned*)(lds + S_SELF);
        if (sf[qy * 33 + n]) mymask |= 1ull << n;
        if (sf[n] | sf[33 + n] | sf[66 + n] | sf[99 + n]) um |= 1ull << n; }
    LAS unsigned char* Kt = lds + S_TILE + w * 8192; LAS unsigned char* Vt = Kt + 4096;
    {
        float mm = -1e30f, ll = 0.f; f32x16 o[2] = {{0}, {0}}; int idx = 0;
        for (int n = 0; n < 33; ++n) { if (!((um >> n) & 1ull)) continue;
            for (int hf = 0; hf < 2; ++hf) { if (n == 32 && hf == 1) break;
                if ((idx++ & 7) != w) continue;
                if (n < 32) { const int page = pt[b * NPAGES + (n >> 1)]; const float* base = ckv + ((size_t)(layer * NPOOL + page) * PAGE + (n & 1) * 64 + 32 * hf) * 512 + g * 64;
                    s_load_half_f32(Kt, Vt, base + 2 * 128, base + 3 * 128, 512, 32, lane); }
                else { s_load_half_f32(Kt, Vt, nullptr, nullptr, 0, 0, lane); LDS_WAIT();
                    s_load_rows_bf16(Kt, Vt, 0, KVS + (size_t)(4 * b) * 768 + 2 * 128 + g * 64, KVS + (size_t)(4 * b) * 768 + 3 * 128 + g * 64, 768, 4, lane); }
                LDS_WAIT(); asm volatile("" ::: "memory");
                const bool selq = (mymask >> n) & 1ull; const int pos0 = 64 * n + 32 * hf;
                flash32(Kt, Vt, 0, qf, mm, ll, o, lane, [&](int kk) { return selq && (pos0 + kk <= PAST + qy); });
                LDS_WAIT(); asm volatile("" ::: "memory"); } }
        ll = psum(ll);
        __syncthreads();
        s_write_partial(lds, w, lane, mm, ll, o);
        __syncthreads();
        s_merge(lds, 8, tid, g1, acc);
        __syncthreads();
    }
    {
        float mm = -1e30f, ll = 0.f; f32x16 o[2] = {{0}, {0}};
        for (int ht = w; ht < 17; ht += 8) {
            if (ht < 16) { const float* base = cwin + ((size_t)(layer * DECB + b) * 512 + 32 * ht) * 256 + g * 64; s_load_half_f32(Kt, Vt, base, base + 128, 256, 32, lane); }
            else { s_load_half_f32(Kt, Vt, nullptr, nullptr, 0, 0, lane); LDS_WAIT();
                s_load_rows_bf16(Kt, Vt, 0, KVS + (size_t)(4 * b) * 768 + 4 * 128 + g * 64, KVS + (size_t)(4 * b) * 768 + 5 * 128 + g * 64, 768, 4, lane); }
            LDS_WAIT(); asm volatile("" ::: "memory");
            const int i0 = 32 * ht;
            flash32(Kt, Vt, 0, qf, mm, ll, o, lane, [&](int kk) { const int ix = i0 + kk; return ix >= qy && ix <= 512 + qy; });
            LDS_WAIT(); asm volatile("" ::: "memory"); }
        ll = psum(ll);
        __syncthreads();
        s_write_partial(lds, w, lane, mm, ll, o);
        __syncthreads();
        s_merge(lds, 8, tid, g2, acc);
    }
    { const int jj = tid & 31; const size_t mr = (size_t)MP + 4 * b + (jj >> 3); const int hd = 8 * g + (jj & 7);
#pragma unroll
      for (int i = 0; i < 4; ++i) { const int d = (tid >> 5) + 16 * i; OB[mr * 1024 + hd * 64 + d] = (bf16_t)f2bf(acc[i]); } }
    __syncthreads();
}
}

constexpr int N_PHASES = 4 + 4 * 12;
__global__ void __launch_bounds__(NWAVES * 64, 2) mega_fwd(Args args) {
    extern __shared__ __attribute__((aligned(16))) unsigned char lds_raw[];
    Frame F;
    F.lds = (LAS unsigned char*)lds_raw; F.tid = threadIdx.x; F.lane = F.tid & 63; F.wave = __builtin_amdgcn_readfirstlane(F.tid >> 6);
    F.G = gridDim.x; { const int bx = blockIdx.x; F.vcu = (F.G % 8 == 0) ? (bx % 8) * (F.G / 8) + bx / 8 : bx; }
    F.ws = args.ws; F.out = args.out;
    unsigned char* ws0 = args.ws; float* out0 = args.out; int layer0 = 0;
#define PH_LOCALS unsigned char* ws = ws0; asm volatile("" : "+s"(ws)); float* outl = out0; asm volatile("" : "+s"(outl)); int layer = layer0; asm volatile("" : "+s"(layer)); const int j = layer >> 1; (void)j; int bx = (int)blockIdx.x; asm volatile("" : "+s"(bx)); (void)bx; F.ws = ws; F.out = outl; { const int G_ = F.G; F.vcu = (G_ % 8 == 0) ? (bx % 8) * (G_ / 8) + bx / 8 : bx; } { int t_ = threadIdx.x; asm volatile("" : "+v"(t_)); F.tid = t_; F.lane = t_ & 63; F.wave = __builtin_amdgcn_readfirstlane(t_ >> 6); }
    for (int u = F.tid; u < (LDS_BYTES - LDSCTL_OFF) / 4; u += NWAVES * 64) ((LAS unsigned*)(F.lds + LDSCTL_OFF))[u] = 0u;
    __syncthreads();
    const int lo = args.ph_lo, hi = args.ph_hi;
    XcdBarrier bar = xcd_barrier_post((unsigned*)(ws0 + WS_CTL) + CW_BAR, (volatile LAS unsigned*)(F.lds + MISC_OFF) + 8);
    int ph = 0;
#define IN_PH() (lo <= ph && ph < hi)
#ifndef ONLY_SITE
#define SITE(k) true
#else
#define SITE(k) ((k) == ONLY_SITE)
#endif
#define END_PH() do { if (lo <= ph && ph + 1 < hi) xcd_barrier(bar); ++ph; } while (0)

#ifndef SKIP_P0
    if (IN_PH() && SITE(1)) { PH_LOCALS; p0_prologue(F); }
#endif
    END_PH();
    if (IN_PH() && SITE(2)) { PH_LOCALS;
        { pg8::Gemm g{(const bf16_t*)(ws + WS_PB), (const bf16_t*)(ws + WS_W_PROJ), DPLE, DPLE, DPLE}; pg8::Sched S; S.init(4 * MT / 256, 4, F.G, bx, DPLE, DPLE);
          S.b_pm_mul = pg8::Sched::rmul(MT / 256); S.b_pm_bytes = (long)1024 * DPLE * 2;
          pg8::EpiBf16G<false> E{(bf16_t*)(ws + WS_PP), D, nullptr, 0};
          pg8::gemm_phase(F.lds, g, S, E); }
    }
    END_PH();
    if (IN_PH() && SITE(21)) { PH_LOCALS;
        load_b1p(F);
        { pg8::Gemm g{(const bf16_t*)(ws + WS_CS), (const bf16_t*)(ws + WS_W_CMP1), 1024, 2048, 2048}; pg8::Sched S; S.init(512, 1, F.G, bx, 1024, 2048);
          S.b_pm_mul = pg8::Sched::rmul(128); S.b_pm_bytes = (long)256 * 2048 * 2;
          pg8::EpiBf16G<true> E{(bf16_t*)(ws + WS_HIDS), 256, (const LAS float*)(F.lds + LDS_B1P_OFF), 7};
          pg8::gemm_phase(F.lds, g, S, E); }
    }
    END_PH();
    if (IN_PH() && SITE(3)) { PH_LOCALS; cmp_stage2(F, (const bf16_t*)(ws + WS_HIDS), (const bf16_t*)(ws + WS_W_CMP2), 32768, 131072, (bf16_t*)(ws + WS_KCS)); }
    END_PH();

    for (layer0 = 0; layer0 < DEPTH; ++layer0) {
        if ((layer0 & 1) == 0) {
            if (IN_PH() && SITE(4)) { PH_LOCALS;
                pg8::Gemm g{(const bf16_t*)(ws + WS_XB), (const bf16_t*)(ws + WS_W_NSA_IN) + (size_t)j * NSA_NP * 1024, D, D, D}; pg8::Sched S; S.init(MT / 256, NSA_NP / 256, F.G, bx, D, D);
                pg8::EpiNsaIn E{(bf16_t*)(ws + WS_QB), (bf16_t*)(ws + WS_KV6), (bf16_t*)(ws + WS_KVS), (float*)(ws + WS_G32), F.out, j};
                pg8::gemm_phase(F.lds, g, S, E);
            }
            END_PH();
            if (IN_PH() && SITE(5)) { PH_LOCALS;
                load_b1p(F);
                pg8::Gemm g{(const bf16_t*)(ws + WS_KV6), (const bf16_t*)(ws + WS_W_CMP1) + (size_t)j * 2 * 256 * 2048, 1024, 2048, 2048}; pg8::Sched S; S.init(16, 1, F.G, bx, 1024, 2048);
                S.b_pm_mul = pg8::Sched::rmul(8); S.b_pm_bytes = (long)256 * 2048 * 2;
                pg8::EpiBf16G<true> E{(bf16_t*)(ws + WS_HIDP), 256, (const LAS float*)(F.lds + LDS_B1P_OFF) + j * 512, 3};
                pg8::gemm_phase(F.lds, g, S, E);
            }
            END_PH();
            if (IN_PH() && SITE(6)) { PH_LOCALS; cmp_stage2(F, (const bf16_t*)(ws + WS_HIDP), (const bf16_t*)(ws + WS_W_CMP2) + (size_t)j * 2 * 64 * 256, 2048, 4096, (bf16_t*)(ws + WS_KCP)); }
            END_PH();
            if (IN_PH() && SITE(7)) { PH_LOCALS;
                for (int it = F.vcu; it < 1024; it += F.G) { const int k = it >> 8, a16 = (it >> 4) & 15, bg = it & 15;
                    const int qblk = k == 0 ? 63 - a16 : k == 1 ? 32 + a16 : k == 2 ? 31 - a16 : a16;
                    att::nsa_prompt_item(F.lds, bg >> 1, qblk, bg & 1, (const bf16_t*)(ws + WS_QB), (const bf16_t*)(ws + WS_KV6), (const bf16_t*)(ws + WS_KCP), (const float*)(ws + WS_G32), (bf16_t*)(ws + WS_OB)); }
            }
            END_PH();
            if (IN_PH() && SITE(22)) { PH_LOCALS;
                for (int q = F.vcu; q < 256; q += F.G)
                    att::nsa_sample_item(F.lds, q >> 1, q & 1, j, (const bf16_t*)(ws + WS_QB), (const bf16_t*)(ws + WS_KVS), (const bf16_t*)(ws + WS_KCS), (const float*)(ws + WS_G32),
                                         (const float*)in_ptr(2), (const float*)in_ptr(3), (const int*)in_ptr(7), (bf16_t*)(ws + WS_OB));
            }
            END_PH();
            if (IN_PH() && SITE(8)) { PH_LOCALS;
                pg8::Gemm g{(const bf16_t*)(ws + WS_OB), (const bf16_t*)(ws + WS_W_NSA_OUT) + (size_t)j * D * D, D, D, D}; pg8::Sched S; S.init(MT / 256, 4, F.G, bx, D, D);
                pg8::EpiResid E{(const float*)(ws + WS_X32), (float*)(ws + WS_PRE)};
                pg8::gemm_phase(F.lds, g, S, E);
            }
            END_PH();
        } else {
            if (IN_PH() && SITE(9)) { PH_LOCALS;
                pg8::Gemm g{(const bf16_t*)(ws + WS_XB), (const bf16_t*)(ws + WS_W_RG_IN) + (size_t)j * 2048 * D, D, D, D}; pg8::Sched S; S.init(MT / 256, 8, F.G, bx, D, D);
                pg8::EpiRgIn E{(bf16_t*)(ws + WS_GG), (bf16_t*)(ws + WS_RECB), F.out, j};
                pg8::gemm_phase(F.lds, g, S, E);
            }
            END_PH();
            if (IN_PH() && SITE(10)) { PH_LOCALS; rg_conv_phase(F, (const bf16_t*)(ws + WS_RECB), (const float*)in_ptr(17) + (size_t)j * 4 * D, (const float*)in_ptr(18) + (size_t)j * D,
                                         (const float*)in_ptr(5) + (size_t)j * DECB * 3 * D, (bf16_t*)(ws + WS_REC)); }
            END_PH();
            if (IN_PH() && SITE(11)) { PH_LOCALS;
                pg8::Gemm g{(const bf16_t*)(ws + WS_REC), (const bf16_t*)(ws + WS_W_RG_G) + (size_t)j * 8 * 256 * 256, D, 256, 256}; pg8::Sched S; S.init(MT / 256, 8, F.G, bx, D, 256);
                S.a_pn_mul = pg8::Sched::rmul(2); S.a_pn_bytes = 256 * 2;
                pg8::EpiRgGate E{(float*)(ws + WS_AA), (float*)(ws + WS_UU)};
                pg8::gemm_phase(F.lds, g, S, E);
            }
            END_PH();
            if (IN_PH() && SITE(12)) { PH_LOCALS; scan1_phase(F, (const float*)(ws + WS_AA), (const float*)(ws + WS_UU), (const bf16_t*)(ws + WS_REC), (const float*)in_ptr(20) + (size_t)j * D, (const float*)in_ptr(22) + (size_t)j * D, (const float*)in_ptr(23) + (size_t)j * D, (float*)(ws + WS_CA), (float*)(ws + WS_CH)); }
            END_PH();
            if (IN_PH() && SITE(13)) { PH_LOCALS; scan2_phase(F, (const float*)(ws + WS_AA), (const float*)(ws + WS_UU), (const bf16_t*)(ws + WS_REC), (const float*)in_ptr(20) + (size_t)j * D, (const float*)in_ptr(22) + (size_t)j * D, (const float*)in_ptr(23) + (size_t)j * D, (const float*)(ws + WS_CA), (const float*)(ws + WS_CH), (const bf16_t*)(ws + WS_GG), (bf16_t*)(ws + WS_HG),
                                       (const float*)in_ptr(4) + (size_t)j * DECB * D, F.out, j); }
            END_PH();
            if (IN_PH() && SITE(14)) { PH_LOCALS;
                pg8::Gemm g{(const bf16_t*)(ws + WS_HG), (const bf16_t*)(ws + WS_W_RG_OUT) + (size_t)j * D * D, D, D, D}; pg8::Sched S; S.init(MT / 256, 4, F.G, bx, D, D);
                pg8::EpiResid E{(const float*)(ws + WS_X32), (float*)(ws + WS_PRE)};
                pg8::gemm_phase(F.lds, g, S, E);
            }
            END_PH();
        }
        if (IN_PH() && SITE(15)) { PH_LOCALS; ln_phase(F, (const float*)(ws + WS_PRE), (const float*)in_ptr(29) + (size_t)layer * D, (const float*)in_ptr(30) + (size_t)layer * D, (float*)(ws + WS_H32), (bf16_t*)(ws + WS_HB)); }
        END_PH();
        if (IN_PH() && SITE(16)) { PH_LOCALS;
            pg8::Gemm g{(const bf16_t*)(ws + WS_HB), (const bf16_t*)(ws + WS_W_UP) + (size_t)layer * 6144 * D, D, D, D}; pg8::Sched S; S.init(MT / 256, 24, F.G, bx, D, D);
            pg8::EpiUp E{(bf16_t*)(ws + WS_U), F.out, layer};
            pg8::gemm_phase(F.lds, g, S, E);
        }
        END_PH();
        if (IN_PH() && SITE(17)) { PH_LOCALS; ffn_conv_phase(F, (const bf16_t*)(ws + WS_U), (const float*)in_ptr(26) + (size_t)layer * 3 * 6144, (const float*)in_ptr(27) + (size_t)layer * 6144,
                                      (const float*)in_ptr(6) + (size_t)layer * DECB * 2 * 6144, (bf16_t*)(ws + WS_ACT)); }
        END_PH();
        if (IN_PH() && SITE(18)) { PH_LOCALS;
            pg8::Gemm g{(const bf16_t*)(ws + WS_ACT), (const bf16_t*)(ws + WS_W_DOWN) + (size_t)layer * D * DFF, DFF, DFF, DFF}; pg8::Sched S; S.init(MT / 256, 4, F.G, bx, DFF, DFF);
            pg8::EpiResid E{(const float*)(ws + WS_H32), (float*)(ws + WS_PRE)};
            pg8::gemm_phase(F.lds, g, S, E);
        }
        END_PH();
        if (IN_PH() && SITE(19)) { PH_LOCALS; ln_phase(F, (const float*)(ws + WS_PRE), (const float*)in_ptr(31) + (size_t)layer * D, (const float*)in_ptr(32) + (size_t)layer * D, (float*)(ws + WS_H32), (bf16_t*)(ws + WS_HB)); }
        END_PH();
        if (IN_PH() && SITE(20)) { PH_LOCALS;
            pg8::Gemm g{(const bf16_t*)(ws + WS_HB), (const bf16_t*)(ws + WS_W_GATE) + (size_t)layer * D * D, D, D, D}; pg8::Sched S; S.init(MT / 256, 4, F.G, bx, D, D);
            pg8::EpiPle E{(const float*)(ws + WS_H32), (const bf16_t*)(ws + WS_PP) + (size_t)layer * MT * D, (float*)(ws + WS_X32), (bf16_t*)(ws + WS_XB), F.out, layer == DEPTH - 1 ? 1 : 0};
            pg8::gemm_phase(F.lds, g, S, E);
        }
        END_PH();
    }
}

extern "C" void kernel_launch(void* const* d_in, const int* in_sizes, int n_in, void* d_out, int out_size, void* d_ws, size_t ws_size, hipStream_t stream) {
    static int grid = 0;
    if (grid == 0) {
        if (n_in != 35 || (size_t)out_size != O_END || ws_size < WS_END) { fprintf(stderr, "kernel_launch: unexpected problem (n_in %d, out %d, ws %zu need %zu)\n", n_in, out_size, ws_size, (size_t)WS_END); grid = -1; return; }
        int dev = 0, cus = 0, per_cu = 0;
        if (hipGetDevice(&dev) != hipSuccess || hipDeviceGetAttribute(&cus, hipDeviceAttributeMultiprocessorCount, dev) != hipSuccess) { grid = -1; return; }
        if (hipFuncSetAttribute((const void*)mega_fwd, hipFuncAttributeMaxDynamicSharedMemorySize, LDS_BYTES) != hipSuccess) { fprintf(stderr, "kernel_launch: hipFuncSetAttribute failed\n"); grid = -1; return; }
        if (hipOccupancyMaxActiveBlocksPerMultiprocessor(&per_cu, (const void*)mega_fwd, NWAVES * 64, LDS_BYTES) != hipSuccess || per_cu < 1)
            fprintf(stderr, "kernel_launch: occupancy query reports %d blocks per CU\n", per_cu);
        (void)hipGetLastError();
        grid = cus;
    }
    if (grid < 0) return;
    hipMemsetAsync((char*)d_ws + WS_CTL, 0, CTL_ZERO_BYTES, stream);
    Args a{};
    for (int i = 0; i < 35; ++i) a.in[i] = d_in[i];
    a.out = (float*)d_out; a.ws = (unsigned char*)d_ws;
#if MK_ONE_LAUNCH
    a.ph_lo = 0; a.ph_hi = N_PHASES;
    hipLaunchKernelGGL(mega_fwd, dim3(grid), dim3(NWAVES * 64), LDS_BYTES, stream, a);
#else
    for (int p = 0; p < N_PHASES; ++p) { a.ph_lo = p; a.ph_hi = p + 1; hipLaunchKernelGGL(mega_fwd, dim3(grid), dim3(NWAVES * 64), LDS_BYTES, stream, a); }
#endif
}
```

Baseline: 5.569 ms.

## Fuse RG-LRU gate math into GEMM epilogue, batch loads, add probe reps

Computes the RG-LRU gate coefficients (sigmoid gates, decay a, and scaled input u) in the gate GEMM epilogue, using a precomputed softplus table stored in workspace. The scan phases then read a and u directly instead of recomputing them per step. It also batches global loads in several setup copy loops and in the FFN conv rows to raise memory-level parallelism, and passes the thread id explicitly. Adds a PROBE_MASK/REPS mechanism for repeating phases when timing. The risks are extra epilogue work and higher register pressure in the GEMM.

```diff
diff --git a/kernel.hip b/kernel.hip
--- a/kernel.hip
+++ b/kernel.hip
@@ -4,6 +4,9 @@
 
 #ifndef MK_ONE_LAUNCH
 #define MK_ONE_LAUNCH 1
+#endif
+#ifndef PROBE_MASK
+#define PROBE_MASK 0ull
 #endif
 
 #define LAS __attribute__((address_space(3)))
@@ -82,7 +85,8 @@
 constexpr size_t WS_CA = WS_UU + 66 * MiB;
 constexpr size_t WS_CH = WS_CA + 1 * MiB;
 constexpr size_t WS_HG = WS_CH + 1 * MiB;
-constexpr size_t WS_END = WS_HG + 33 * MiB;
+constexpr size_t WS_SPT = WS_HG + 33 * MiB;
+constexpr size_t WS_END = WS_SPT + 1 * MiB;
 
 constexpr int CW_BAR = 4096;
 
@@ -100,6 +104,8 @@
 __device__ __forceinline__ float sigm(float x) { return 1.f / (1.f + __expf(-x)); }
 __device__ __forceinline__ float gelu_t(float x) { const float u = 0.7978845608028654f * (x + 0.044715f * x * x * x); return x / (1.f + __expf(-2.f * u)); }
 __device__ __forceinline__ float ex2(float x) { return __builtin_amdgcn_exp2f(x); }
+__device__ __forceinline__ void unpack8(const u32x4& w, float (&f)[8]) { f[0] = bflo(w.x); f[1] = bfhi(w.x); f[2] = bflo(w.y); f[3] = bfhi(w.y); f[4] = bflo(w.z); f[5] = bfhi(w.z); f[6] = bflo(w.w); f[7] = bfhi(w.w); }
+__device__ __forceinline__ int make_tid(int wave) { unsigned ones = ~0u; asm volatile("" : "+s"(ones)); asm volatile("" : "+s"(wave)); return wave * 64 + (int)__builtin_amdgcn_mbcnt_hi(ones, __builtin_amdgcn_mbcnt_lo(ones, 0u)); }
 #define LDS_WAIT() asm volatile("s_waitcnt lgkmcnt(0)" ::: "memory")
 #define VM_WAIT() asm volatile("s_waitcnt vmcnt(0)" ::: "memory")
 
@@ -131,9 +137,8 @@
 };
 
 template <class Epi>
-__device__ __forceinline__ void gemm_phase(LAS unsigned char* lds, const Gemm g, const Sched& S, const Epi& E) {
-    int tid_ = threadIdx.x; asm volatile("" : "+v"(tid_));
-    const int tid = tid_, wid = __builtin_amdgcn_readfirstlane(tid >> 6), lane = tid & 63, wr = wid >> 2, wc = wid & 3, fr = lane & 15, fq = lane >> 4;
+__device__ __forceinline__ void gemm_phase(LAS unsigned char* lds, const Gemm g, const Sched& S, const Epi& E, int tid_in) {
+    const int tid = tid_in, wid = __builtin_amdgcn_readfirstlane(tid >> 6), lane = tid & 63, wr = wid >> 2, wc = wid & 3, fr = lane & 15, fq = lane >> 4;
     int K_ = g.K; asm volatile("" : "+s"(K_));
     const int K = K_, nt = K / BK;
     unsigned voffA, voffB;
@@ -347,10 +352,28 @@
 };
 
 struct EpiRgGate {
-    float* AA; float* UU;
+    const bf16_t* REC; const float* ga_b; const float* gx_b; const float* spt; float* AA; float* UU;
     __device__ __forceinline__ void operator()(const f32x4 (&acc)[2][2][4][2], const Unit& u, int wr, int wc, int fr, int fq) const {
-        const unsigned lo = (unsigned)(((wr * 64 + fr) * D + wc * 32 + 8 * fq) * 4); const int cU = (u.pn >> 1) * 256 + (u.pn & 1) * 128;
-        EPI_PIECES( char* op = (char*)(bj ? UU : AA) + ((size_t)rowU * D + cU) * 4; ST_F32X8(op + lo, v0, v1); )
+        const int cU = (u.pn >> 1) * 256 + (u.pn & 1) * 128, cL = wc * 32 + 8 * fq;
+        const unsigned lo4 = (unsigned)(((wr * 64 + fr) * D + cL) * 4), lo2 = lo4 >> 1;
+        float gab[8], gxb[8], sp[8];
+#pragma unroll
+        for (int e = 0; e < 8; ++e) { gab[e] = ga_b[cU + cL + e]; gxb[e] = gx_b[cU + cL + e]; sp[e] = spt[cU + cL + e]; }
+        constexpr float L2E = 1.4426950408889634f;
+#pragma unroll
+        for (int ai = 0; ai < 2; ++ai)
+#pragma unroll
+            for (int m = 0; m < 4; ++m) { const size_t ue = (size_t)(u.pm * BM + ai * HALF + m * 16) * D + cU;
+                float rec[8]; unpack8(*(const u32x4*)((const char*)REC + ue * 2 + lo2), rec);
+                f32x4 av[2], uv[2];
+#pragma unroll
+                for (int e = 0; e < 8; ++e) { const float pa = acc[ai][0][m][e >> 2][e & 3] + gab[e], px = acc[ai][1][m][e >> 2][e & 3] + gxb[e];
+                    const float r = __builtin_amdgcn_rcpf(1.f + ex2(-L2E * pa)), ig = __builtin_amdgcn_rcpf(1.f + ex2(-L2E * px));
+                    const float t = sp[e] * r, a = ex2(t), a2 = ex2(2.f * t);
+                    av[e >> 2][e & 3] = a; uv[e >> 2][e & 3] = __builtin_amdgcn_sqrtf(fmaxf(1.f - a2, 0.f)) * ig * rec[e]; }
+                char* ap = (char*)AA + ue * 4; char* up = (char*)UU + ue * 4;
+                ST_F32X8(ap + lo4, av[0], av[1]); ST_F32X8(up + lo4, uv[0], uv[1]);
+                asm volatile("" ::: "memory"); }
     }
 };
 }
@@ -369,9 +392,9 @@
 #define XB_SPIN(cond, bar) do { unsigned _sp = 0; while (cond) { __builtin_amdgcn_s_sleep(1); \
     if ((++_sp & 255u) == 0u) { if (xb_ld(&(bar)[XB_TMO])) break; if (_sp > XB_SPIN_CAP) { atomicAdd(&(bar)[XB_TMO], 1u); break; } } } } while (0)
 struct XcdBarrier { unsigned* bar; unsigned x; volatile LAS unsigned* st; };
-__device__ __forceinline__ XcdBarrier xcd_barrier_post(unsigned* bar, volatile LAS unsigned* st) {
+__device__ __forceinline__ XcdBarrier xcd_barrier_post(unsigned* bar, volatile LAS unsigned* st, int tid) {
     XcdBarrier b; b.bar = bar; b.x = xb_xcc_id(); b.st = st;
-    if (threadIdx.x == 0) (void)xb_add(&bar[XB_XCNT(b.x)], 1u);
+    if (tid == 0) (void)xb_add(&bar[XB_XCNT(b.x)], 1u);
     return b;
 }
 __device__ __forceinline__ void xcd_barrier_complete(unsigned* bar, unsigned x, unsigned& nloc, unsigned& nx) {
@@ -387,10 +410,10 @@
     }
     nloc = mine > 0u ? mine : 1u; nx = cnt > 0u ? cnt : 1u;
 }
-__device__ __forceinline__ void xcd_barrier(const XcdBarrier& b) {
+__device__ __forceinline__ void xcd_barrier(const XcdBarrier& b, int tid) {
     asm volatile("s_waitcnt vmcnt(0)" ::: "memory");
     __syncthreads();
-    if (threadIdx.x == 0) {
+    if (tid == 0) {
         unsigned* bar = b.bar;
         __builtin_amdgcn_s_waitcnt(0);
         unsigned nloc = b.st[0], nx = b.st[1];
@@ -476,33 +499,50 @@
         { const int i = r / I_SQ, q = r % I_SQ, kb = q / 32, nb = q % 32;
             tr_item((const float*)in_ptr(34) + (size_t)i * 1024 * 1024, 1024, 64 * kb, 32 * nb, 32, (bf16_t*)(ws + WS_W_GATE) + (size_t)i * 1024 * 1024, 1024, 32 * nb, scr, lane); }
     }
-    for (int m = gw; m < MT; m += NGW) {
-        const float* src = (m < MP) ? (const float*)in_ptr(0) + (size_t)m * D : (const float*)in_ptr(1) + (size_t)(m - MP) * D;
-        float* x32 = (float*)(ws + WS_X32) + (size_t)m * D; bf16_t* xb = (bf16_t*)(ws + WS_XB) + (size_t)m * D;
-#pragma unroll
-        for (int jj = 0; jj < 4; ++jj) { const f32x4 v = *((const f32x4*)src + lane + 64 * jj); *((f32x4*)x32 + lane + 64 * jj) = v;
-            u32x2 w; w.x = pk2(v[0], v[1]); w.y = pk2(v[2], v[3]); *((u32x2*)xb + lane + 64 * jj) = w; }
-    }
-    for (int rr = gw; rr < 4 * MT; rr += NGW) { const int i = rr / MT, m = rr % MT;
-        const float* src = (m < MP) ? (const float*)in_ptr(8) + ((size_t)i * MP + m) * DPLE : (const float*)in_ptr(9) + ((size_t)i * MS + (m - MP)) * DPLE;
-        const f32x4 v = *((const f32x4*)src + lane); u32x2 w; w.x = pk2(v[0], v[1]); w.y = pk2(v[2], v[3]);
-        *((u32x2*)((bf16_t*)(ws + WS_PB) + (size_t)rr * DPLE) + lane) = w; }
+    for (int m0 = 2 * gw; m0 < MT; m0 += 2 * NGW) {
+        f32x4 v[2][4];
+#pragma unroll
+        for (int r = 0; r < 2; ++r) { const int m = m0 + r; const float* src = (m < MP) ? (const float*)in_ptr(0) + (size_t)m * D : (const float*)in_ptr(1) + (size_t)(m - MP) * D;
+#pragma unroll
+            for (int jj = 0; jj < 4; ++jj) v[r][jj] = *((const f32x4*)src + lane + 64 * jj); }
+#pragma unroll
+        for (int r = 0; r < 2; ++r) { const int m = m0 + r; float* x32 = (float*)(ws + WS_X32) + (size_t)m * D; bf16_t* xb = (bf16_t*)(ws + WS_XB) + (size_t)m * D;
+#pragma unroll
+            for (int jj = 0; jj < 4; ++jj) { *((f32x4*)x32 + lane + 64 * jj) = v[r][jj]; u32x2 w; w.x = pk2(v[r][jj][0], v[r][jj][1]); w.y = pk2(v[r][jj][2], v[r][jj][3]); *((u32x2*)xb + lane + 64 * jj) = w; } }
+    }
+    for (int r0 = 8 * gw; r0 < 4 * MT; r0 += 8 * NGW) {
+        f32x4 v[8];
+#pragma unroll
+        for (int r = 0; r < 8; ++r) { const int rr = r0 + r, i = rr / MT, m = rr % MT;
+            const float* src = (m < MP) ? (const float*)in_ptr(8) + ((size_t)i * MP + m) * DPLE : (const float*)in_ptr(9) + ((size_t)i * MS + (m - MP)) * DPLE;
+            v[r] = *((const f32x4*)src + lane); }
+#pragma unroll
+        for (int r = 0; r < 8; ++r) { u32x2 w; w.x = pk2(v[r][0], v[r][1]); w.y = pk2(v[r][2], v[r][3]); *((u32x2*)((bf16_t*)(ws + WS_PB) + (size_t)(r0 + r) * DPLE) + lane) = w; }
+    }
     { const int* pt = (const int*)in_ptr(7); const float* ckv = (const float*)in_ptr(2); bf16_t* cs = (bf16_t*)(ws + WS_CS);
       const int kv = lane >> 5, gg = (lane >> 4) & 1, c4 = lane & 15;
-      for (int rr = gw; rr < 2 * DECB * PAST; rr += NGW) { const int layer = rr / (DECB * PAST), q = rr % (DECB * PAST), b = q / PAST, t = q % PAST;
-          const int page = pt[b * NPAGES + (t >> 7)];
-          const f32x4 v = *((const f32x4*)(ckv + ((size_t)(layer * NPOOL + page) * PAGE + (t & 127)) * 512) + lane);
-          u32x2 w; w.x = pk2(v[0], v[1]); w.y = pk2(v[2], v[3]);
-          *(u32x2*)(cs + ((size_t)(((layer * 2 + kv) * DECB + b) * 2 + gg) * PAST + t) * 64 + c4 * 4) = w; } }
+      for (int it = gw; it < 2 * DECB * NPAGES * 4; it += NGW) { const int qr = it & 3, ps = (it >> 2) & 15, b = (it >> 6) & 127, layer = it >> 13;
+          const int page = pt[b * NPAGES + ps]; const float* srow = ckv + ((size_t)(layer * NPOOL + page) * PAGE + qr * 32) * 512;
+          bf16_t* drow = cs + ((size_t)(((layer * 2 + kv) * DECB + b) * 2 + gg) * PAST + ps * 128 + qr * 32) * 64 + c4 * 4;
+#pragma unroll
+          for (int r0 = 0; r0 < 32; r0 += 8) { f32x4 v[8];
+#pragma unroll
+              for (int r = 0; r < 8; ++r) v[r] = *((const f32x4*)(srow + (size_t)(r0 + r) * 512) + lane);
+#pragma unroll
+              for (int r = 0; r < 8; ++r) { u32x2 w; w.x = pk2(v[r][0], v[r][1]); w.y = pk2(v[r][2], v[r][3]); *(u32x2*)(drow + (size_t)(r0 + r) * 64) = w; } } } }
+    for (int o = F.vcu * 512 + F.tid; o < 2 * D; o += F.G * 512) ((float*)(ws + WS_SPT))[o] = -8.f * 1.4426950408889634f * log1pf(__expf(-((const float*)in_ptr(23))[o]));
     for (int it = gw; it < 4 * 4 * 32; it += NGW) { const int mt = it >> 7, hc = (it >> 5) & 3, sl = it & 31; const int h = hc * 64 + lane;
         const float* pe = (const float*)in_ptr(12) + (size_t)mt * 2048; const float* w1 = (const float*)in_ptr(13) + (size_t)mt * 2048 * 256;
         float s = 0.f;
 #pragma unroll 8
         for (int k = 0; k < 64; ++k) { const int kk = sl * 64 + k; s += pe[kk] * w1[(size_t)kk * 256 + h]; }
         ((float*)(ws + WS_B1PART))[(mt * 32 + sl) * 256 + h] = s; }
-    { const f32x4* src = (const f32x4*)in_ptr(3); f32x4* dst = (f32x4*)(F.out + O_WINS);
-      const size_t per = (size_t)508 * 64, tot = (size_t)2 * DECB * per;
-      for (size_t e = (size_t)gw * 64 + lane; e < tot; e += (size_t)NGW * 64) { const size_t jb = e / per, q = e % per; dst[jb * (512 * 64) + q] = src[jb * (512 * 64) + 4 * 64 + q]; } }
+    for (int jb = F.vcu; jb < 2 * DECB; jb += F.G) { const f32x4* src = (const f32x4*)in_ptr(3) + (size_t)jb * (512 * 64) + 4 * 64; f32x4* dst = (f32x4*)(F.out + O_WINS) + (size_t)jb * (512 * 64);
+        for (int k0 = 0; k0 < 64; k0 += 8) { f32x4 v[8];
+#pragma unroll
+            for (int k = 0; k < 8; ++k) { const int idx = F.tid + 512 * (k0 + k); if (idx < 508 * 64) v[k] = src[idx]; }
+#pragma unroll
+            for (int k = 0; k < 8; ++k) { const int idx = F.tid + 512 * (k0 + k); if (idx < 508 * 64) dst[idx] = v[k]; } } }
 }
 
 __device__ __forceinline__ void load_b1p(Frame& F) {
@@ -547,8 +587,21 @@
     }
 }
 
-__device__ __forceinline__ void unpack8(const u32x4& w, float (&f)[8]) { f[0] = bflo(w.x); f[1] = bfhi(w.x); f[2] = bflo(w.y); f[3] = bfhi(w.y); f[4] = bflo(w.z); f[5] = bfhi(w.z); f[6] = bflo(w.w); f[7] = bfhi(w.w); }
-
+
+template <int NR> __device__ __forceinline__ void ffn_conv_rows(const bf16_t* U, bf16_t* ACT, int row0, int c, const float (&w)[2][3][8], const float (&bb)[2][8], float (&p2)[2][8], float (&p1)[2][8]) {
+    u32x4 ua[NR], ub[NR];
+#pragma unroll
+    for (int r = 0; r < NR; ++r) { ua[r] = *(const u32x4*)(U + (size_t)(row0 + r) * 6144 + c); ub[r] = *(const u32x4*)(U + (size_t)(row0 + r) * 6144 + DFF + c); }
+#pragma unroll
+    for (int r = 0; r < NR; ++r) { float cur[2][8], res[8]; unpack8(ua[r], cur[0]); unpack8(ub[r], cur[1]);
+#pragma unroll
+        for (int e = 0; e < 8; ++e) {
+            const float xa = bb[0][e] + p2[0][e] * w[0][0][e] + p1[0][e] * w[0][1][e] + cur[0][e] * w[0][2][e];
+            const float xb = bb[1][e] + p2[1][e] * w[1][0][e] + p1[1][e] * w[1][1][e] + cur[1][e] * w[1][2][e];
+            res[e] = gelu_t(xa) * xb; p2[0][e] = p1[0][e]; p1[0][e] = cur[0][e]; p2[1][e] = p1[1][e]; p1[1][e] = cur[1][e]; }
+        u32x4 o; o.x = pk2(res[0], res[1]); o.y = pk2(res[2], res[3]); o.z = pk2(res[4], res[5]); o.w = pk2(res[6], res[7]);
+        *(u32x4*)(ACT + (size_t)(row0 + r) * DFF + c) = o; }
+}
 __device__ __forceinline__ void ffn_conv_phase(Frame& F, const bf16_t* U, const float* cw, const float* cb, const float* state  , bf16_t* ACT) {
     const int gt = F.vcu * 512 + F.tid, NT = F.G * 512;
     constexpr int CG = DFF / 8;
@@ -567,29 +620,20 @@
 #pragma unroll
             for (int e = 0; e < 4; ++e) { bb[h][e] = a[e]; bb[h][4 + e] = b[e]; } }
         float p2[2][8], p1[2][8];
-        int row0, nrows;
-        if (!samp) { row0 = rc * 16; nrows = 16; const int t0 = row0 & 2047;
+        if (!samp) { const int row0 = rc * 16, t0 = row0 & 2047;
 #pragma unroll
             for (int h = 0; h < 2; ++h) {
                 if (t0 == 0) {
 #pragma unroll
                     for (int e = 0; e < 8; ++e) { p2[h][e] = 0.f; p1[h][e] = 0.f; } }
-                else { unpack8(*(const u32x4*)(U + (size_t)(row0 - 2) * 6144 + h * DFF + c), p2[h]); unpack8(*(const u32x4*)(U + (size_t)(row0 - 1) * 6144 + h * DFF + c), p1[h]); } } }
-        else { row0 = MP + rc * 4; nrows = 4;
+                else { unpack8(*(const u32x4*)(U + (size_t)(row0 - 2) * 6144 + h * DFF + c), p2[h]); unpack8(*(const u32x4*)(U + (size_t)(row0 - 1) * 6144 + h * DFF + c), p1[h]); } }
+            ffn_conv_rows<8>(U, ACT, row0, c, w, bb, p2, p1); ffn_conv_rows<8>(U, ACT, row0 + 8, c, w, bb, p2, p1); }
+        else { const int row0 = MP + rc * 4;
 #pragma unroll
             for (int h = 0; h < 2; ++h) { const float* s0 = state + ((size_t)rc * 2 + 0) * 6144 + h * DFF + c; const float* s1 = state + ((size_t)rc * 2 + 1) * 6144 + h * DFF + c;
 #pragma unroll
-                for (int e = 0; e < 8; ++e) { p2[h][e] = s0[e]; p1[h][e] = s1[e]; } } }
-        for (int r = 0; r < nrows; ++r) {
-            float cur[2][8], res[8];
-            unpack8(*(const u32x4*)(U + (size_t)(row0 + r) * 6144 + c), cur[0]); unpack8(*(const u32x4*)(U + (size_t)(row0 + r) * 6144 + DFF + c), cur[1]);
-#pragma unroll
-            for (int e = 0; e < 8; ++e) {
-                const float ua = bb[0][e] + p2[0][e] * w[0][0][e] + p1[0][e] * w[0][1][e] + cur[0][e] * w[0][2][e];
-                const float ub = bb[1][e] + p2[1][e] * w[1][0][e] + p1[1][e] * w[1][1][e] + cur[1][e] * w[1][2][e];
-                res[e] = gelu_t(ua) * ub; p2[0][e] = p1[0][e]; p1[0][e] = cur[0][e]; p2[1][e] = p1[1][e]; p1[1][e] = cur[1][e]; }
-            u32x4 o; o.x = pk2(res[0], res[1]); o.y = pk2(res[2], res[3]); o.z = pk2(res[4], res[5]); o.w = pk2(res[6], res[7]);
-            *(u32x4*)(ACT + (size_t)(row0 + r) * DFF + c) = o; }
+                for (int e = 0; e < 8; ++e) { p2[h][e] = s0[e]; p1[h][e] = s1[e]; } }
+            ffn_conv_rows<4>(U, ACT, row0, c, w, bb, p2, p1); }
     }
 }
 
@@ -623,34 +667,39 @@
     }
 }
 
-struct RgCoef { float gab, gxb, sp; };
-__device__ __forceinline__ RgCoef rg_coef(const float* ga_b, const float* gx_b, const float* lam, int c) { RgCoef k; k.gab = ga_b[c]; k.gxb = gx_b[c]; k.sp = -8.f * log1pf(__expf(-lam[c])); return k; }
-__device__ __forceinline__ void rg_au(const RgCoef& k, float pa, float px, float rec, float& a, float& u) {
-    const float r = sigm(pa + k.gab), ig = sigm(px + k.gxb), la = k.sp * r; a = __expf(la); u = sqrtf(-expm1f(2.f * la)) * ig * rec; }
-__device__ __forceinline__ void scan1_phase(Frame& F, const float* AA, const float* UU, const bf16_t* REC, const float* ga_b, const float* gx_b, const float* lam, float* CA, float* CH) {
+__device__ __forceinline__ void scan1_phase(Frame& F, const float* AA, const float* UU, float* CA, float* CH) {
     for (int it = F.vcu; it < BATCH * 32 * 2; it += F.G) { const int bc = it >> 1, c = (it & 1) * 512 + F.tid; const int b = bc >> 5, ch = bc & 31;
-        const RgCoef k = rg_coef(ga_b, gx_b, lam, c);
         const size_t r0 = (size_t)b * SEQ + ch * 64; float a = 1.f, h = 0.f;
-#pragma unroll 4
-        for (int t = 0; t < 64; ++t) { float at, ut; rg_au(k, AA[(r0 + t) * D + c], UU[(r0 + t) * D + c], bf2f(REC[(r0 + t) * D + c]), at, ut); h = at * h + ut; a *= at; }
+#pragma unroll
+        for (int t0 = 0; t0 < 64; t0 += 16) { float at[16], ut[16];
+#pragma unroll
+            for (int t = 0; t < 16; ++t) { at[t] = AA[(r0 + t0 + t) * D + c]; ut[t] = UU[(r0 + t0 + t) * D + c]; }
+#pragma unroll
+            for (int t = 0; t < 16; ++t) { h = at[t] * h + ut[t]; a *= at[t]; } }
         CA[(size_t)bc * D + c] = a; CH[(size_t)bc * D + c] = h; }
 }
-__device__ __forceinline__ void scan2_phase(Frame& F, const float* AA, const float* UU, const bf16_t* REC, const float* ga_b, const float* gx_b, const float* lam, const float* CA, const float* CH, const bf16_t* GG, bf16_t* HG, const float* h0s  , float* out, int j) {
+__device__ __forceinline__ void scan2_phase(Frame& F, const float* AA, const float* UU, const float* CA, const float* CH, const bf16_t* GG, bf16_t* HG, const float* h0s  , float* out, int j) {
     constexpr int NPI = BATCH * 32 * 2, NSI = DECB * 2;
     for (int it = F.vcu; it < NPI + NSI; it += F.G) {
         if (it < NPI) { const int bc = it >> 1, c = (it & 1) * 512 + F.tid; const int b = bc >> 5, ch = bc & 31;
-            const RgCoef k = rg_coef(ga_b, gx_b, lam, c);
             float h = 0.f;
-            for (int kk = 0; kk < ch; ++kk) h = CA[(size_t)(b * 32 + kk) * D + c] * h + CH[(size_t)(b * 32 + kk) * D + c];
+#pragma unroll
+            for (int k0 = 0; k0 < 32; k0 += 16) { float ca[16], chh[16];
+#pragma unroll
+                for (int k = 0; k < 16; ++k) { const bool on = (k0 + k) < ch; ca[k] = on ? CA[(size_t)(b * 32 + k0 + k) * D + c] : 1.f; chh[k] = on ? CH[(size_t)(b * 32 + k0 + k) * D + c] : 0.f; }
+#pragma unroll
+                for (int k = 0; k < 16; ++k) h = ca[k] * h + chh[k]; }
             const size_t r0 = (size_t)b * SEQ + ch * 64;
-#pragma unroll 4
-            for (int t = 0; t < 64; ++t) { float at, ut; rg_au(k, AA[(r0 + t) * D + c], UU[(r0 + t) * D + c], bf2f(REC[(r0 + t) * D + c]), at, ut); h = at * h + ut;
-                HG[(r0 + t) * D + c] = (bf16_t)f2bf(h * bf2f(GG[(r0 + t) * D + c])); }
+#pragma unroll
+            for (int t0 = 0; t0 < 64; t0 += 16) { float at[16], ut[16]; bf16_t gv[16];
+#pragma unroll
+                for (int t = 0; t < 16; ++t) { at[t] = AA[(r0 + t0 + t) * D + c]; ut[t] = UU[(r0 + t0 + t) * D + c]; gv[t] = GG[(r0 + t0 + t) * D + c]; }
+#pragma unroll
+                for (int t = 0; t < 16; ++t) { h = at[t] * h + ut[t]; HG[(r0 + t0 + t) * D + c] = (bf16_t)f2bf(h * bf2f(gv[t])); } }
             if (ch == 31) out[O_HP + (size_t)(j * BATCH + b) * D + c] = h; }
         else { const int q = it - NPI, b = q >> 1, c = (q & 1) * 512 + F.tid; float h = h0s[(size_t)b * D + c];
-            const RgCoef k = rg_coef(ga_b, gx_b, lam, c);
-#pragma unroll
-            for (int s = 0; s < 4; ++s) { const size_t r = (size_t)MP + b * 4 + s; float at, ut; rg_au(k, AA[r * D + c], UU[r * D + c], bf2f(REC[r * D + c]), at, ut); h = at * h + ut; HG[r * D + c] = (bf16_t)f2bf(h * bf2f(GG[r * D + c])); }
+#pragma unroll
+            for (int s = 0; s < 4; ++s) { const size_t r = (size_t)MP + b * 4 + s; h = AA[r * D + c] * h + UU[r * D + c]; HG[r * D + c] = (bf16_t)f2bf(h * bf2f(GG[r * D + c])); }
             out[O_HS + (size_t)(j * DECB + b) * D + c] = h; }
     }
 }
@@ -708,8 +757,8 @@
     *(LAS u32x4*)(Kt + koff(key, c16)) = rk; *(LAS u32x4*)(Vt + key * 128 + ((c16 ^ (((key >> 1) & 1) << 2)) << 4)) = rv;
 }
 
-__device__ __forceinline__ void nsa_prompt_item(LAS unsigned char* lds, int b, int qblk, int g, const bf16_t* QB, const bf16_t* KV6, const bf16_t* KCP, const float* G32, bf16_t* OB) {
-    int tid_ = threadIdx.x; asm volatile("" : "+v"(tid_));
+__device__ __forceinline__ void nsa_prompt_item(LAS unsigned char* lds, int b, int qblk, int g, const bf16_t* QB, const bf16_t* KV6, const bf16_t* KCP, const float* G32, bf16_t* OB, int tid_in) {
+    int tid_ = tid_in; asm volatile("" : "+v"(tid_));
     const int tid = tid_, lane = tid & 63, w = __builtin_amdgcn_readfirstlane(tid >> 6), q = lane & 31, hi = lane >> 5;
     const int t0 = 32 * qblk, t = t0 + q, cur = qblk >> 1, head = 8 * g + w; const size_t m = (size_t)b * SEQ + t;
 #pragma unroll
@@ -872,8 +921,8 @@
 }
 
 __device__ __forceinline__ void nsa_sample_item(LAS unsigned char* lds, int b, int g, int layer, const bf16_t* QB, const bf16_t* KVS, const bf16_t* KCS, const float* G32,
-                                                const float* ckv, const float* cwin, const int* pt, bf16_t* OB) {
-    int tid_ = threadIdx.x; asm volatile("" : "+v"(tid_));
+                                                const float* ckv, const float* cwin, const int* pt, bf16_t* OB, int tid_in) {
+    int tid_ = tid_in; asm volatile("" : "+v"(tid_));
     const int tid = tid_, lane = tid & 63, w = __builtin_amdgcn_readfirstlane(tid >> 6), j = lane & 31, hi = lane >> 5, qy = j >> 3, hh = j & 7;
     const size_t ms = (size_t)MP + 4 * b + qy; const int head = 8 * g + hh;
 #pragma unroll
@@ -885,6 +934,7 @@
     for (int ks = 0; ks < 4; ++ks) qf[ks] = *(const bf16x8*)(QB + ms * 1024 + head * 64 + 16 * ks + 8 * hi);
     const float g0 = G32[ms * 48 + g * 24 + hh * 3 + 0], g1 = G32[ms * 48 + g * 24 + hh * 3 + 1], g2 = G32[ms * 48 + g * 24 + hh * 3 + 2];
     float acc[4] = {0.f, 0.f, 0.f, 0.f};
+    if (tid < 8) ((LAS unsigned*)(lds + S_SELF))[tid] = 0u;
     __syncthreads();
     if (w < 4) {
         f32x16 s = s_tile(lds + S_KC, 32 * w, qf, lane); float mx = -1e30f;
@@ -912,12 +962,12 @@
     __syncthreads();
     if (tid < 132) { const int q4 = tid / 33, n = tid % 33; const float v = ((const LAS float*)(lds + S_IMPS))[q4 * 33 + n]; int rank = 0;
         for (int np = 0; np < 33; ++np) { const float vp = ((const LAS float*)(lds + S_IMPS))[q4 * 33 + np]; rank += (vp > v || (vp == v && np < n)) ? 1 : 0; }
-        ((LAS unsigned*)(lds + S_SELF))[q4 * 33 + n] = rank < 16 ? 1u : 0u; }
-    __syncthreads();
-    unsigned long long mymask = 0ull, um = 0ull;
-    for (int n = 0; n < 33; ++n) { const LAS unsigned* sf = (const LAS unsigned*)(lds + S_SELF);
-        if (sf[qy * 33 + n]) mymask |= 1ull << n;
-        if (sf[n] | sf[33 + n] | sf[66 + n] | sf[99 + n]) um |= 1ull << n; }
+        if (rank < 16) __hip_atomic_fetch_or((LAS unsigned*)(lds + S_SELF) + q4 * 2 + (n >> 5), 1u << (n & 31), __ATOMIC_RELAXED, __HIP_MEMORY_SCOPE_WORKGROUP); }
+    __syncthreads();
+    unsigned long long mymask, um;
+    { const LAS unsigned* sf = (const LAS unsigned*)(lds + S_SELF);
+      mymask = (unsigned long long)sf[qy * 2] | ((unsigned long long)sf[qy * 2 + 1] << 32);
+      um = (unsigned long long)(sf[0] | sf[2] | sf[4] | sf[6]) | ((unsigned long long)(sf[1] | sf[3] | sf[5] | sf[7]) << 32); }
     LAS unsigned char* Kt = lds + S_TILE + w * 8192; LAS unsigned char* Vt = Kt + 4096;
     {
         float mm = -1e30f, ll = 0.f; f32x16 o[2] = {{0}, {0}}; int idx = 0;
@@ -966,15 +1016,16 @@
 __global__ void __launch_bounds__(NWAVES * 64, 2) mega_fwd(Args args) {
     extern __shared__ __attribute__((aligned(16))) unsigned char lds_raw[];
     Frame F;
-    F.lds = (LAS unsigned char*)lds_raw; F.tid = threadIdx.x; F.lane = F.tid & 63; F.wave = __builtin_amdgcn_readfirstlane(F.tid >> 6);
-    F.G = gridDim.x; { const int bx = blockIdx.x; F.vcu = (F.G % 8 == 0) ? (bx % 8) * (F.G / 8) + bx / 8 : bx; }
+    const int wave0 = __builtin_amdgcn_readfirstlane((int)threadIdx.x >> 6);
+    F.lds = (LAS unsigned char*)lds_raw; F.tid = make_tid(wave0); F.lane = F.tid & 63; F.wave = wave0;
+    F.G = gridDim.x; { const int bx0 = blockIdx.x; F.vcu = (F.G % 8 == 0) ? (bx0 % 8) * (F.G / 8) + bx0 / 8 : bx0; }
     F.ws = args.ws; F.out = args.out;
     unsigned char* ws0 = args.ws; float* out0 = args.out; int layer0 = 0;
-#define PH_LOCALS unsigned char* ws = ws0; asm volatile("" : "+s"(ws)); float* outl = out0; asm volatile("" : "+s"(outl)); int layer = layer0; asm volatile("" : "+s"(layer)); const int j = layer >> 1; (void)j; int bx = (int)blockIdx.x; asm volatile("" : "+s"(bx)); (void)bx; F.ws = ws; F.out = outl; { const int G_ = F.G; F.vcu = (G_ % 8 == 0) ? (bx % 8) * (G_ / 8) + bx / 8 : bx; } { int t_ = threadIdx.x; asm volatile("" : "+v"(t_)); F.tid = t_; F.lane = t_ & 63; F.wave = __builtin_amdgcn_readfirstlane(t_ >> 6); }
+#define PH_LOCALS unsigned char* ws = ws0; asm volatile("" : "+s"(ws)); float* outl = out0; asm volatile("" : "+s"(outl)); int layer = layer0; asm volatile("" : "+s"(layer)); const int j = layer >> 1; (void)j; int bx = (int)blockIdx.x; asm volatile("" : "+s"(bx)); (void)bx; F.ws = ws; F.out = outl; { const int G_ = F.G; F.vcu = (G_ % 8 == 0) ? (bx % 8) * (G_ / 8) + bx / 8 : bx; } { const int t_ = make_tid(wave0); F.tid = t_; F.lane = t_ & 63; F.wave = __builtin_amdgcn_readfirstlane(t_ >> 6); }
     for (int u = F.tid; u < (LDS_BYTES - LDSCTL_OFF) / 4; u += NWAVES * 64) ((LAS unsigned*)(F.lds + LDSCTL_OFF))[u] = 0u;
     __syncthreads();
     const int lo = args.ph_lo, hi = args.ph_hi;
-    XcdBarrier bar = xcd_barrier_post((unsigned*)(ws0 + WS_CTL) + CW_BAR, (volatile LAS unsigned*)(F.lds + MISC_OFF) + 8);
+    XcdBarrier bar = xcd_barrier_post((unsigned*)(ws0 + WS_CTL) + CW_BAR, (volatile LAS unsigned*)(F.lds + MISC_OFF) + 8, F.tid);
     int ph = 0;
 #define IN_PH() (lo <= ph && ph < hi)
 #ifndef ONLY_SITE
@@ -982,118 +1033,119 @@
 #else
 #define SITE(k) ((k) == ONLY_SITE)
 #endif
-#define END_PH() do { if (lo <= ph && ph + 1 < hi) xcd_barrier(bar); ++ph; } while (0)
+#define REPS(k) ((((unsigned long long)(PROBE_MASK)) >> (k)) & 1ull ? 2 : 1)
+#define END_PH() do { if (lo <= ph && ph + 1 < hi) xcd_barrier(bar, make_tid(wave0)); ++ph; } while (0)
 
 #ifndef SKIP_P0
-    if (IN_PH() && SITE(1)) { PH_LOCALS; p0_prologue(F); }
+    if (IN_PH() && SITE(1)) for (int rep_ = 0; rep_ < REPS(1); ++rep_) { PH_LOCALS; p0_prologue(F); }
 #endif
     END_PH();
-    if (IN_PH() && SITE(2)) { PH_LOCALS;
+    if (IN_PH() && SITE(2)) for (int rep_ = 0; rep_ < REPS(2); ++rep_) { PH_LOCALS;
         { pg8::Gemm g{(const bf16_t*)(ws + WS_PB), (const bf16_t*)(ws + WS_W_PROJ), DPLE, DPLE, DPLE}; pg8::Sched S; S.init(4 * MT / 256, 4, F.G, bx, DPLE, DPLE);
           S.b_pm_mul = pg8::Sched::rmul(MT / 256); S.b_pm_bytes = (long)1024 * DPLE * 2;
           pg8::EpiBf16G<false> E{(bf16_t*)(ws + WS_PP), D, nullptr, 0};
-          pg8::gemm_phase(F.lds, g, S, E); }
+          pg8::gemm_phase(F.lds, g, S, E, F.tid); }
     }
     END_PH();
-    if (IN_PH() && SITE(21)) { PH_LOCALS;
+    if (IN_PH() && SITE(21)) for (int rep_ = 0; rep_ < REPS(21); ++rep_) { PH_LOCALS;
         load_b1p(F);
         { pg8::Gemm g{(const bf16_t*)(ws + WS_CS), (const bf16_t*)(ws + WS_W_CMP1), 1024, 2048, 2048}; pg8::Sched S; S.init(512, 1, F.G, bx, 1024, 2048);
           S.b_pm_mul = pg8::Sched::rmul(128); S.b_pm_bytes = (long)256 * 2048 * 2;
           pg8::EpiBf16G<true> E{(bf16_t*)(ws + WS_HIDS), 256, (const LAS float*)(F.lds + LDS_B1P_OFF), 7};
-          pg8::gemm_phase(F.lds, g, S, E); }
+          pg8::gemm_phase(F.lds, g, S, E, F.tid); }
     }
     END_PH();
-    if (IN_PH() && SITE(3)) { PH_LOCALS; cmp_stage2(F, (const bf16_t*)(ws + WS_HIDS), (const bf16_t*)(ws + WS_W_CMP2), 32768, 131072, (bf16_t*)(ws + WS_KCS)); }
+    if (IN_PH() && SITE(3)) for (int rep_ = 0; rep_ < REPS(3); ++rep_) { PH_LOCALS; cmp_stage2(F, (const bf16_t*)(ws + WS_HIDS), (const bf16_t*)(ws + WS_W_CMP2), 32768, 131072, (bf16_t*)(ws + WS_KCS)); }
     END_PH();
 
     for (layer0 = 0; layer0 < DEPTH; ++layer0) {
         if ((layer0 & 1) == 0) {
-            if (IN_PH() && SITE(4)) { PH_LOCALS;
+            if (IN_PH() && SITE(4)) for (int rep_ = 0; rep_ < REPS(4); ++rep_) { PH_LOCALS;
                 pg8::Gemm g{(const bf16_t*)(ws + WS_XB), (const bf16_t*)(ws + WS_W_NSA_IN) + (size_t)j * NSA_NP * 1024, D, D, D}; pg8::Sched S; S.init(MT / 256, NSA_NP / 256, F.G, bx, D, D);
                 pg8::EpiNsaIn E{(bf16_t*)(ws + WS_QB), (bf16_t*)(ws + WS_KV6), (bf16_t*)(ws + WS_KVS), (float*)(ws + WS_G32), F.out, j};
-                pg8::gemm_phase(F.lds, g, S, E);
+                pg8::gemm_phase(F.lds, g, S, E, F.tid);
             }
             END_PH();
-            if (IN_PH() && SITE(5)) { PH_LOCALS;
+            if (IN_PH() && SITE(5)) for (int rep_ = 0; rep_ < REPS(5); ++rep_) { PH_LOCALS;
                 load_b1p(F);
                 pg8::Gemm g{(const bf16_t*)(ws + WS_KV6), (const bf16_t*)(ws + WS_W_CMP1) + (size_t)j * 2 * 256 * 2048, 1024, 2048, 2048}; pg8::Sched S; S.init(16, 1, F.G, bx, 1024, 2048);
                 S.b_pm_mul = pg8::Sched::rmul(8); S.b_pm_bytes = (long)256 * 2048 * 2;
                 pg8::EpiBf16G<true> E{(bf16_t*)(ws + WS_HIDP), 256, (const LAS float*)(F.lds + LDS_B1P_OFF) + j * 512, 3};
-                pg8::gemm_phase(F.lds, g, S, E);
+                pg8::gemm_phase(F.lds, g, S, E, F.tid);
             }
             END_PH();
-            if (IN_PH() && SITE(6)) { PH_LOCALS; cmp_stage2(F, (const bf16_t*)(ws + WS_HIDP), (const bf16_t*)(ws + WS_W_CMP2) + (size_t)j * 2 * 64 * 256, 2048, 4096, (bf16_t*)(ws + WS_KCP)); }
+            if (IN_PH() && SITE(6)) for (int rep_ = 0; rep_ < REPS(6); ++rep_) { PH_LOCALS; cmp_stage2(F, (const bf16_t*)(ws + WS_HIDP), (const bf16_t*)(ws + WS_W_CMP2) + (size_t)j * 2 * 64 * 256, 2048, 4096, (bf16_t*)(ws + WS_KCP)); }
             END_PH();
-            if (IN_PH() && SITE(7)) { PH_LOCALS;
+            if (IN_PH() && SITE(7)) for (int rep_ = 0; rep_ < REPS(7); ++rep_) { PH_LOCALS;
                 for (int it = F.vcu; it < 1024; it += F.G) { const int k = it >> 8, a16 = (it >> 4) & 15, bg = it & 15;
                     const int qblk = k == 0 ? 63 - a16 : k == 1 ? 32 + a16 : k == 2 ? 31 - a16 : a16;
-                    att::nsa_prompt_item(F.lds, bg >> 1, qblk, bg & 1, (const bf16_t*)(ws + WS_QB), (const bf16_t*)(ws + WS_KV6), (const bf16_t*)(ws + WS_KCP), (const float*)(ws + WS_G32), (bf16_t*)(ws + WS_OB)); }
+                    att::nsa_prompt_item(F.lds, bg >> 1, qblk, bg & 1, (const bf16_t*)(ws + WS_QB), (const bf16_t*)(ws + WS_KV6), (const bf16_t*)(ws + WS_KCP), (const float*)(ws + WS_G32), (bf16_t*)(ws + WS_OB), F.tid); }
             }
             END_PH();
-            if (IN_PH() && SITE(22)) { PH_LOCALS;
+            if (IN_PH() && SITE(22)) for (int rep_ = 0; rep_ < REPS(22); ++rep_) { PH_LOCALS;
                 for (int q = F.vcu; q < 256; q += F.G)
                     att::nsa_sample_item(F.lds, q >> 1, q & 1, j, (const bf16_t*)(ws + WS_QB), (const bf16_t*)(ws + WS_KVS), (const bf16_t*)(ws + WS_KCS), (const float*)(ws + WS_G32),
-                                         (const float*)in_ptr(2), (const float*)in_ptr(3), (const int*)in_ptr(7), (bf16_t*)(ws + WS_OB));
+                                         (const float*)in_ptr(2), (const float*)in_ptr(3), (const int*)in_ptr(7), (bf16_t*)(ws + WS_OB), F.tid);
             }
             END_PH();
-            if (IN_PH() && SITE(8)) { PH_LOCALS;
+            if (IN_PH() && SITE(8)) for (int rep_ = 0; rep_ < REPS(8); ++rep_) { PH_LOCALS;
                 pg8::Gemm g{(const bf16_t*)(ws + WS_OB), (const bf16_t*)(ws + WS_W_NSA_OUT) + (size_t)j * D * D, D, D, D}; pg8::Sched S; S.init(MT / 256, 4, F.G, bx, D, D);
                 pg8::EpiResid E{(const float*)(ws + WS_X32), (float*)(ws + WS_PRE)};
-                pg8::gemm_phase(F.lds, g, S, E);
+                pg8::gemm_phase(F.lds, g, S, E, F.tid);
             }
             END_PH();
         } else {
-            if (IN_PH() && SITE(9)) { PH_LOCALS;
+            if (IN_PH() && SITE(9)) for (int rep_ = 0; rep_ < REPS(9); ++rep_) { PH_LOCALS;
                 pg8::Gemm g{(const bf16_t*)(ws + WS_XB), (const bf16_t*)(ws + WS_W_RG_IN) + (size_t)j * 2048 * D, D, D, D}; pg8::Sched S; S.init(MT / 256, 8, F.G, bx, D, D);
                 pg8::EpiRgIn E{(bf16_t*)(ws + WS_GG), (bf16_t*)(ws + WS_RECB), F.out, j};
-                pg8::gemm_phase(F.lds, g, S, E);
+                pg8::gemm_phase(F.lds, g, S, E, F.tid);
             }
             END_PH();
-            if (IN_PH() && SITE(10)) { PH_LOCALS; rg_conv_phase(F, (const bf16_t*)(ws + WS_RECB), (const float*)in_ptr(17) + (size_t)j * 4 * D, (const float*)in_ptr(18) + (size_t)j * D,
+            if (IN_PH() && SITE(10)) for (int rep_ = 0; rep_ < REPS(10); ++rep_) { PH_LOCALS; rg_conv_phase(F, (const bf16_t*)(ws + WS_RECB), (const float*)in_ptr(17) + (size_t)j * 4 * D, (const float*)in_ptr(18) + (size_t)j * D,
                                          (const float*)in_ptr(5) + (size_t)j * DECB * 3 * D, (bf16_t*)(ws + WS_REC)); }
             END_PH();
-            if (IN_PH() && SITE(11)) { PH_LOCALS;
+            if (IN_PH() && SITE(11)) for (int rep_ = 0; rep_ < REPS(11); ++rep_) { PH_LOCALS;
                 pg8::Gemm g{(const bf16_t*)(ws + WS_REC), (const bf16_t*)(ws + WS_W_RG_G) + (size_t)j * 8 * 256 * 256, D, 256, 256}; pg8::Sched S; S.init(MT / 256, 8, F.G, bx, D, 256);
                 S.a_pn_mul = pg8::Sched::rmul(2); S.a_pn_bytes = 256 * 2;
-                pg8::EpiRgGate E{(float*)(ws + WS_AA), (float*)(ws + WS_UU)};
-                pg8::gemm_phase(F.lds, g, S, E);
+                pg8::EpiRgGate E{(const bf16_t*)(ws + WS_REC), (const float*)in_ptr(20) + (size_t)j * D, (const float*)in_ptr(22) + (size_t)j * D, (const float*)(ws + WS_SPT) + (size_t)j * D, (float*)(ws + WS_AA), (float*)(ws + WS_UU)};
+                pg8::gemm_phase(F.lds, g, S, E, F.tid);
             }
             END_PH();
-            if (IN_PH() && SITE(12)) { PH_LOCALS; scan1_phase(F, (const float*)(ws + WS_AA), (const float*)(ws + WS_UU), (const bf16_t*)(ws + WS_REC), (const float*)in_ptr(20) + (size_t)j * D, (const float*)in_ptr(22) + (size_t)j * D, (const float*)in_ptr(23) + (size_t)j * D, (float*)(ws + WS_CA), (float*)(ws + WS_CH)); }
+            if (IN_PH() && SITE(12)) for (int rep_ = 0; rep_ < REPS(12); ++rep_) { PH_LOCALS; scan1_phase(F, (const float*)(ws + WS_AA), (const float*)(ws + WS_UU), (float*)(ws + WS_CA), (float*)(ws + WS_CH)); }
             END_PH();
-            if (IN_PH() && SITE(13)) { PH_LOCALS; scan2_phase(F, (const float*)(ws + WS_AA), (const float*)(ws + WS_UU), (const bf16_t*)(ws + WS_REC), (const float*)in_ptr(20) + (size_t)j * D, (const float*)in_ptr(22) + (size_t)j * D, (const float*)in_ptr(23) + (size_t)j * D, (const float*)(ws + WS_CA), (const float*)(ws + WS_CH), (const bf16_t*)(ws + WS_GG), (bf16_t*)(ws + WS_HG),
+            if (IN_PH() && SITE(13)) for (int rep_ = 0; rep_ < REPS(13); ++rep_) { PH_LOCALS; scan2_phase(F, (const float*)(ws + WS_AA), (const float*)(ws + WS_UU), (const float*)(ws + WS_CA), (const float*)(ws + WS_CH), (const bf16_t*)(ws + WS_GG), (bf16_t*)(ws + WS_HG),
                                        (const float*)in_ptr(4) + (size_t)j * DECB * D, F.out, j); }
             END_PH();
-            if (IN_PH() && SITE(14)) { PH_LOCALS;
+            if (IN_PH() && SITE(14)) for (int rep_ = 0; rep_ < REPS(14); ++rep_) { PH_LOCALS;
                 pg8::Gemm g{(const bf16_t*)(ws + WS_HG), (const bf16_t*)(ws + WS_W_RG_OUT) + (size_t)j * D * D, D, D, D}; pg8::Sched S; S.init(MT / 256, 4, F.G, bx, D, D);
                 pg8::EpiResid E{(const float*)(ws + WS_X32), (float*)(ws + WS_PRE)};
-                pg8::gemm_phase(F.lds, g, S, E);
+                pg8::gemm_phase(F.lds, g, S, E, F.tid);
             }
             END_PH();
         }
-        if (IN_PH() && SITE(15)) { PH_LOCALS; ln_phase(F, (const float*)(ws + WS_PRE), (const float*)in_ptr(29) + (size_t)layer * D, (const float*)in_ptr(30) + (size_t)layer * D, (float*)(ws + WS_H32), (bf16_t*)(ws + WS_HB)); }
+        if (IN_PH() && SITE(15)) for (int rep_ = 0; rep_ < REPS(15); ++rep_) { PH_LOCALS; ln_phase(F, (const float*)(ws + WS_PRE), (const float*)in_ptr(29) + (size_t)layer * D, (const float*)in_ptr(30) + (size_t)layer * D, (float*)(ws + WS_H32), (bf16_t*)(ws + WS_HB)); }
         END_PH();
-        if (IN_PH() && SITE(16)) { PH_LOCALS;
+        if (IN_PH() && SITE(16)) for (int rep_ = 0; rep_ < REPS(16); ++rep_) { PH_LOCALS;
             pg8::Gemm g{(const bf16_t*)(ws + WS_HB), (const bf16_t*)(ws + WS_W_UP) + (size_t)layer * 6144 * D, D, D, D}; pg8::Sched S; S.init(MT / 256, 24, F.G, bx, D, D);
             pg8::EpiUp E{(bf16_t*)(ws + WS_U), F.out, layer};
-            pg8::gemm_phase(F.lds, g, S, E);
+            pg8::gemm_phase(F.lds, g, S, E, F.tid);
         }
         END_PH();
-        if (IN_PH() && SITE(17)) { PH_LOCALS; ffn_conv_phase(F, (const bf16_t*)(ws + WS_U), (const float*)in_ptr(26) + (size_t)layer * 3 * 6144, (const float*)in_ptr(27) + (size_t)layer * 6144,
+        if (IN_PH() && SITE(17)) for (int rep_ = 0; rep_ < REPS(17); ++rep_) { PH_LOCALS; ffn_conv_phase(F, (const bf16_t*)(ws + WS_U), (const float*)in_ptr(26) + (size_t)layer * 3 * 6144, (const float*)in_ptr(27) + (size_t)layer * 6144,
                                       (const float*)in_ptr(6) + (size_t)layer * DECB * 2 * 6144, (bf16_t*)(ws + WS_ACT)); }
         END_PH();
-        if (IN_PH() && SITE(18)) { PH_LOCALS;
+        if (IN_PH() && SITE(18)) for (int rep_ = 0; rep_ < REPS(18); ++rep_) { PH_LOCALS;
             pg8::Gemm g{(const bf16_t*)(ws + WS_ACT), (const bf16_t*)(ws + WS_W_DOWN) + (size_t)layer * D * DFF, DFF, DFF, DFF}; pg8::Sched S; S.init(MT / 256, 4, F.G, bx, DFF, DFF);
             pg8::EpiResid E{(const float*)(ws + WS_H32), (float*)(ws + WS_PRE)};
-            pg8::gemm_phase(F.lds, g, S, E);
+            pg8::gemm_phase(F.lds, g, S, E, F.tid);
         }
         END_PH();
-        if (IN_PH() && SITE(19)) { PH_LOCALS; ln_phase(F, (const float*)(ws + WS_PRE), (const float*)in_ptr(31) + (size_t)layer * D, (const float*)in_ptr(32) + (size_t)layer * D, (float*)(ws + WS_H32), (bf16_t*)(ws + WS_HB)); }
+        if (IN_PH() && SITE(19)) for (int rep_ = 0; rep_ < REPS(19); ++rep_) { PH_LOCALS; ln_phase(F, (const float*)(ws + WS_PRE), (const float*)in_ptr(31) + (size_t)layer * D, (const float*)in_ptr(32) + (size_t)layer * D, (float*)(ws + WS_H32), (bf16_t*)(ws + WS_HB)); }
         END_PH();
-        if (IN_PH() && SITE(20)) { PH_LOCALS;
+        if (IN_PH() && SITE(20)) for (int rep_ = 0; rep_ < REPS(20); ++rep_) { PH_LOCALS;
             pg8::Gemm g{(const bf16_t*)(ws + WS_HB), (const bf16_t*)(ws + WS_W_GATE) + (size_t)layer * D * D, D, D, D}; pg8::Sched S; S.init(MT / 256, 4, F.G, bx, D, D);
             pg8::EpiPle E{(const float*)(ws + WS_H32), (const bf16_t*)(ws + WS_PP) + (size_t)layer * MT * D, (float*)(ws + WS_X32), (bf16_t*)(ws + WS_XB), F.out, layer == DEPTH - 1 ? 1 : 0};
-            pg8::gemm_phase(F.lds, g, S, E);
+            pg8::gemm_phase(F.lds, g, S, E, F.tid);
         }
         END_PH();
     }
```

Measured after the change: 5.003 ms. 1.11x faster.
